# Kernel optimization log

Hardware: AMD Instinct MI355X
Metric: run time of the kernel (lower is better)

Reference implementation:

```python
"""Hybrid bidirectional backbone block for a flow-matching generator over latent tokens.

Four post-norm (DeepNorm) layers. Each layer applies adaLN-modulated token mixing through
four parallel head groups (HGRN2, RWKV-7, gated DeltaNet, mLSTM). The groups share one
combined input projection and one output projection. An adaLN-modulated squared-ReLU MLP
follows. Context tokens form an un-noised prefix processed by the same weights and
modulated by c_ctx. Every latent scan starts from the matching direction's final context
state, and context tokens never read latent tokens.

Inputs:  x (BATCH, SEQ, D_MODEL), c (BATCH, D_MODEL), ctx (BATCH, CTX_LEN, D_MODEL),
         c_ctx (D_MODEL,), and per-layer weights stacked on a leading DEPTH axis.
Output:  latent stream (BATCH, SEQ, D_MODEL).
"""
import math
import jax
import jax.numpy as jnp
from jax import lax
import numpy as np

D_MODEL = 1024
BATCH = 4
SEQ = 4096
DEPTH = 4

GRID_W = 64
CTX_LEN = 256
N_GROUPS = 4
D_MIX = D_MODEL
GROUP_W = D_MIX // N_GROUPS
HEAD_DIM = 64
GROUP_HEADS = GROUP_W // HEAD_DIM
D_FF = 4 * D_MODEL
CHUNK = 64
RWKV_DECAY_RANK = 64
RWKV_AAA_RANK = 64
RWKV_GATE_RANK = 128
GDN_CONV_W = 5
LN_EPS = 1e-5
RWKV_GN_EPS = 64e-5
NORM_EPS = 1e-6
DEEPNORM_ALPHA = (2.0 * DEPTH) ** 0.25
DEEPNORM_BETA = (8.0 * DEPTH) ** -0.25
A_COLS = (GROUP_W, GROUP_W, 2 * GROUP_W, GROUP_W)
B_COLS = (GROUP_W, GROUP_W, GROUP_W, 2 * RWKV_DECAY_RANK, 2 * RWKV_AAA_RANK, RWKV_GATE_RANK)
C_COLS = (3 * GROUP_W, 2 * GROUP_HEADS, 2 * GROUP_HEADS, GROUP_W)
D_COLS = (3 * GROUP_W, 2 * GROUP_HEADS, 2 * GROUP_HEADS, GROUP_W)
GROUP_COLS = (sum(A_COLS), sum(B_COLS), sum(C_COLS), sum(D_COLS))
D_IN = sum(GROUP_COLS)


def split_cols(t, widths):
    offsets = [int(o) for o in np.cumsum(widths)[:-1]]
    return jnp.split(t, offsets, axis=-1)


def layer_norm(t, g, b):
    tf = t.astype(jnp.float32)
    mu = jnp.mean(tf, -1, keepdims=True)
    var = jnp.mean(jnp.square(tf - mu), -1, keepdims=True)
    return ((tf - mu) * lax.rsqrt(var + LN_EPS) * g + b).astype(t.dtype)


def modulate(t, shift, scale):
    return t * (1 + scale) + shift


def squared_relu_mlp(h, w1, w2):
    return jnp.square(jax.nn.relu(h @ w1)) @ w2


def to_col_major(t):
    bsz, n, ch = t.shape
    rows = n // GRID_W
    return t.reshape(bsz, rows, GRID_W, ch).transpose(0, 2, 1, 3).reshape(bsz, n, ch)


def from_col_major(t):
    bsz, n, ch = t.shape
    rows = n // GRID_W
    return t.reshape(bsz, GRID_W, rows, ch).transpose(0, 2, 1, 3).reshape(bsz, n, ch)


def split_heads(t):
    return t.reshape(t.shape[:-1] + (GROUP_HEADS, HEAD_DIM))


def heads(t):
    return jnp.swapaxes(split_heads(t), -2, -3)


def unheads(t):
    t = jnp.swapaxes(t, -2, -3)
    return t.reshape(t.shape[:-2] + (GROUP_W,))


def head_scalars(t):
    return jnp.swapaxes(t, -1, -2)


def l2_normalize(t):
    return t * lax.rsqrt(jnp.sum(t * t, -1, keepdims=True) + 1e-12)


def head_l2(t):
    return l2_normalize(split_heads(t)).reshape(t.shape)


def head_rms_norm(t, g):
    th = split_heads(t)
    th = th * lax.rsqrt(jnp.mean(th * th, -1, keepdims=True) + NORM_EPS)
    return th.reshape(t.shape) * g


def group_norm(t, g, b):
    mu = jnp.mean(t, -1, keepdims=True)
    var = jnp.mean(jnp.square(t - mu), -1, keepdims=True)
    tn = (t - mu) * lax.rsqrt(var + RWKV_GN_EPS)
    return tn.reshape(t.shape[:-2] + (GROUP_W,)) * g + b


def dir_shared(t):
    return jnp.stack([t, jnp.flip(t, axis=1)])


def dir_own(t):
    fwd, bwd = jnp.split(t, 2, axis=-1)
    return jnp.stack([fwd, jnp.flip(bwd, axis=1)])


def dir_sum(t):
    return t[0] + jnp.flip(t[1], axis=1)


def to_chunks(t, axis):
    n = t.shape[axis]
    t = t.reshape(t.shape[:axis] + (n // CHUNK, CHUNK) + t.shape[axis + 1:])
    return jnp.moveaxis(t, axis, 0)


def from_chunks(t):
    t = jnp.moveaxis(t, 0, -3)
    return t.reshape(t.shape[:-3] + (t.shape[-3] * t.shape[-2], t.shape[-1]))


def token_shift(t, mu):
    pad = jnp.pad(t, ((0, 0), (1, 1), (0, 0)))
    return t + mu * (0.5 * (pad[:, :-2] + pad[:, 2:]) - t)


def depthwise_conv(t, w):
    k = w.shape[0]
    return lax.conv_general_dilated(t, w.astype(t.dtype)[:, None, :], window_strides=(1,),
                                    padding=[(k // 2, k // 2)],
                                    dimension_numbers=('NWC', 'WIO', 'NWC'),
                                    feature_group_count=t.shape[-1])


def chunk_gla(q, k, v, log_f, s0):
    """S_t = diag(f_t) S_{t-1} + k_t v_t^T, o_t = S_t^T q_t.
    q, k, log_f (..., N, dk); v (..., N, dv); s0 (..., dk, dv)."""
    causal = jnp.tril(jnp.ones((CHUNK, CHUNK), bool))[:, :, None]

    def step(s, inp):
        qc, kc, vc, lfc = inp
        cum = jnp.cumsum(lfc, axis=-2)
        rel = cum[..., :, None, :] - cum[..., None, :, :]
        decay = jnp.exp(jnp.where(causal, rel, -jnp.inf))
        scores = jnp.einsum('...ik,...ijk,...jk->...ij', qc, decay, kc)
        o = (jnp.einsum('...ik,...kv->...iv', qc * jnp.exp(cum), s)
             + jnp.einsum('...ij,...jv->...iv', scores, vc))
        last = cum[..., -1:, :]
        s = (jnp.exp(last[..., 0, :])[..., :, None] * s
             + jnp.einsum('...jk,...jv->...kv', kc * jnp.exp(last - cum), vc))
        return s, o

    xs = tuple(to_chunks(t, t.ndim - 2) for t in (q, k, v, log_f))
    s, o = lax.scan(step, s0, xs)
    return from_chunks(o), s


def chunk_gated_delta(q, k, v, beta, log_a, s0):
    """S_t = a_t (I - b_t k_t k_t^T) S_{t-1} + b_t k_t v_t^T, o_t = S_t^T q_t (WY form per chunk).
    q, k (..., N, dk); v (..., N, dv); beta, log_a (..., N); s0 (..., dk, dv)."""
    eye = jnp.eye(CHUNK, dtype=jnp.float32)
    incl = jnp.tril(jnp.ones((CHUNK, CHUNK), bool))
    strict = jnp.tril(jnp.ones((CHUNK, CHUNK), bool), -1)

    def step(s, inp):
        qc, kc, vc, bc, lac = inp
        cum = jnp.cumsum(lac, axis=-1)
        gam = jnp.exp(jnp.where(incl, cum[..., :, None] - cum[..., None, :], -jnp.inf))
        kb = kc * bc[..., None]
        m = eye + jnp.where(strict, jnp.einsum('...id,...jd->...ij', kb, kc) * gam, 0.0)
        rhs = jnp.concatenate([vc * bc[..., None], kb * jnp.exp(cum)[..., None]], axis=-1)
        sol = lax.linalg.triangular_solve(m, rhs, left_side=True, lower=True, unit_diagonal=True)
        u, w = sol[..., :HEAD_DIM], sol[..., HEAD_DIM:]
        v_new = u - jnp.einsum('...ik,...kv->...iv', w, s)
        attn = jnp.einsum('...id,...jd->...ij', qc, kc) * gam
        o = (jnp.einsum('...ik,...kv->...iv', qc * jnp.exp(cum)[..., None], s)
             + jnp.einsum('...ij,...jv->...iv', attn, v_new))
        last = cum[..., -1:]
        s = (jnp.exp(last)[..., None] * s
             + jnp.einsum('...jk,...jv->...kv', kc * jnp.exp(last - cum)[..., None], v_new))
        return s, o

    xs = (to_chunks(q, q.ndim - 2), to_chunks(k, k.ndim - 2), to_chunks(v, v.ndim - 2),
          to_chunks(beta, beta.ndim - 1), to_chunks(log_a, log_a.ndim - 1))
    s, o = lax.scan(step, s0, xs)
    return from_chunks(o), s


def chunk_mlstm(q, k, v, log_i, log_f, state):
    """Stabilised mLSTM: C_t = f C + i k v^T, n_t = f n + i k, h_t = (C_t^T q_t) / max(|n_t.q_t|, exp(-m_t)).
    q, k (..., N, dk); v (..., N, dv); log_i, log_f (..., N); state (C, n, m)."""
    incl = jnp.tril(jnp.ones((CHUNK, CHUNK), bool))

    def step(carry, inp):
        cmat, nvec, m = carry
        qc, kc, vc, lic, lfc = inp
        b = jnp.cumsum(lfc, axis=-1)
        dlog = jnp.where(incl, b[..., :, None] - b[..., None, :] + lic[..., None, :], -jnp.inf)
        inter = b + m[..., None]
        m_i = jnp.maximum(inter, jnp.max(dlog, -1))
        dw = jnp.exp(dlog - m_i[..., None])
        iw = jnp.exp(inter - m_i)
        sc = jnp.einsum('...id,...jd->...ij', qc, kc) * dw
        num = (iw[..., None] * jnp.einsum('...ik,...kv->...iv', qc, cmat)
               + jnp.einsum('...ij,...jv->...iv', sc, vc))
        den = iw * jnp.einsum('...ik,...k->...i', qc, nvec) + jnp.sum(sc, -1)
        h = num / jnp.maximum(jnp.abs(den), jnp.exp(-m_i))[..., None]
        bl = b[..., -1]
        src = bl[..., None] - b + lic
        m_new = jnp.maximum(bl + m, jnp.max(src, -1))
        carry_w = jnp.exp(bl + m - m_new)
        wj = jnp.exp(src - m_new[..., None])
        cmat = carry_w[..., None, None] * cmat + jnp.einsum('...jk,...jv->...kv', kc * wj[..., None], vc)
        nvec = carry_w[..., None] * nvec + jnp.einsum('...jk,...j->...k', kc, wj)
        return (cmat, nvec, m_new), h

    xs = (to_chunks(q, q.ndim - 2), to_chunks(k, k.ndim - 2), to_chunks(v, v.ndim - 2),
          to_chunks(log_i, log_i.ndim - 1), to_chunks(log_f, log_f.ndim - 1))
    state, h = lax.scan(step, state, xs)
    return from_chunks(h), state


def rwkv7_scan(r, decay, k, v, kk, a, s0):
    """S_t = S_{t-1} (diag(w_t) - kk_t^T (kk_t * a_t)) + v_t k_t^T, o_t = S_t r_t.
    inputs (2, B, N, H, HD); s0 (2, B, H, dv, dk)."""
    def step(s, inp):
        rt, wt, kt, vt, kkt, at = inp
        sa = jnp.einsum('...vk,...k->...v', s, kkt)
        s = (s * wt[..., None, :] - sa[..., :, None] * (kkt * at)[..., None, :]
             + vt[..., :, None] * kt[..., None, :])
        return s, jnp.einsum('...vk,...k->...v', s, rt)

    xs = tuple(jnp.moveaxis(t, 2, 0) for t in (r, decay, k, v, kk, a))
    s, o = lax.scan(step, s0, xs)
    return jnp.moveaxis(o, 0, 2), s


def hgrn2_mixer(cols_ctx, cols_lat, gamma, layer, norm_g):
    lb_cum = jnp.cumsum(jax.nn.softmax(gamma.astype(jnp.float32), axis=0), axis=0)
    lb = (lb_cum[layer] - lb_cum[0])[:, None, None, :]

    def prep(cols):
        q, i, f, g = split_cols(cols.astype(jnp.float32), A_COLS)
        log_f = jnp.logaddexp(jnp.log(lb), jnp.log1p(-lb) + jax.nn.log_sigmoid(dir_own(f)))
        k = -jnp.expm1(log_f)
        return (heads(dir_shared(q)), heads(k), heads(dir_shared(i)), heads(log_f)), g

    def finish(o, g):
        return head_rms_norm(dir_sum(unheads(o)), norm_g) * jax.nn.silu(g)

    xs_ctx, g_ctx = prep(cols_ctx)
    s0 = jnp.zeros((2, cols_ctx.shape[0], GROUP_HEADS, HEAD_DIM, HEAD_DIM), jnp.float32)
    o_ctx, s_ctx = chunk_gla(*xs_ctx, s0)
    xs_lat, g_lat = prep(cols_lat)
    o_lat, _ = chunk_gla(*xs_lat, s_ctx)
    return finish(o_ctx, g_ctx), finish(o_lat, g_lat)


def rwkv7_mixer(cols_ctx, cols_lat, mu, w0, w2, a0, a2, g2, k_k, k_a, r_k, ln_g, ln_b):
    def prep(cols):
        cols = token_shift(cols.astype(jnp.float32), mu)
        r, k, v, wd, ad, gd = split_cols(cols, B_COLS)
        w = -jax.nn.softplus(-(w0[:, None, None, :] + jnp.einsum('dbnr,drc->dbnc', jnp.tanh(dir_own(wd)), w2))) - 0.5
        decay = jnp.exp(-jnp.exp(w))
        a = jax.nn.sigmoid(a0[:, None, None, :] + jnp.einsum('dbnr,drc->dbnc', dir_own(ad), a2))
        kk = l2_normalize(split_heads(k * k_k))
        k_dir = dir_shared(k) * (1 + (a - 1) * k_a)
        gate = jax.nn.sigmoid(gd) @ g2
        xs = (split_heads(dir_shared(r)), split_heads(decay), split_heads(k_dir),
              split_heads(dir_shared(v)), dir_shared(kk), split_heads(a))
        return xs, gate

    def finish(o, xs, gate):
        r2, _, k2, v2, _, _ = xs
        bonus = jnp.sum(r2 * k2 * r_k, -1, keepdims=True) * v2
        y = group_norm(dir_sum(o), ln_g, ln_b) + dir_sum(bonus).reshape(gate.shape)
        return y * gate

    xs_ctx, g_ctx = prep(cols_ctx)
    s0 = jnp.zeros((2, cols_ctx.shape[0], GROUP_HEADS, HEAD_DIM, HEAD_DIM), jnp.float32)
    o_ctx, s_ctx = rwkv7_scan(*xs_ctx, s0)
    xs_lat, g_lat = prep(cols_lat)
    o_lat, _ = rwkv7_scan(*xs_lat, s_ctx)
    return finish(o_ctx, xs_ctx, g_ctx), finish(o_lat, xs_lat, g_lat)


def gated_deltanet_mixer(cols_ctx, cols_lat, conv_w, a_log, dt_bias, norm_g):
    def prep(cols):
        qkv, beta, alpha, g = split_cols(cols.astype(jnp.float32), C_COLS)
        q, k, v = jnp.split(jax.nn.silu(depthwise_conv(qkv, conv_w)), 3, axis=-1)
        q = head_l2(q) * HEAD_DIM ** -0.5
        k = head_l2(k)
        beta = jax.nn.sigmoid(dir_own(beta))
        log_a = -jnp.exp(a_log)[:, None, None, :] * jax.nn.softplus(dir_own(alpha) + dt_bias[:, None, None, :])
        xs = (heads(dir_shared(q)), heads(dir_shared(k)), heads(dir_shared(v)),
              head_scalars(beta), head_scalars(log_a))
        return xs, g

    def finish(o, g):
        return head_rms_norm(dir_sum(unheads(o)), norm_g) * jax.nn.silu(g)

    xs_ctx, g_ctx = prep(cols_ctx)
    s0 = jnp.zeros((2, cols_ctx.shape[0], GROUP_HEADS, HEAD_DIM, HEAD_DIM), jnp.float32)
    o_ctx, s_ctx = chunk_gated_delta(*xs_ctx, s0)
    xs_lat, g_lat = prep(cols_lat)
    o_lat, _ = chunk_gated_delta(*xs_lat, s_ctx)
    return finish(o_ctx, g_ctx), finish(o_lat, g_lat)


def mlstm_mixer(cols_ctx, cols_lat, i_bias, f_bias, norm_g):
    def prep(cols):
        qkv, ig, fg, og = split_cols(cols.astype(jnp.float32), D_COLS)
        q, k, v = jnp.split(qkv, 3, axis=-1)
        k = k * HEAD_DIM ** -0.5
        log_i = dir_own(ig) + i_bias[:, None, None, :]
        log_f = jax.nn.log_sigmoid(dir_own(fg) + f_bias[:, None, None, :])
        xs = (heads(dir_shared(q)), heads(dir_shared(k)), heads(dir_shared(v)),
              head_scalars(log_i), head_scalars(log_f))
        return xs, og

    def finish(h, og):
        return head_rms_norm(dir_sum(unheads(h)), norm_g) * jax.nn.sigmoid(og)

    xs_ctx, o_gate_ctx = prep(cols_ctx)
    bsz = cols_ctx.shape[0]
    state0 = (jnp.zeros((2, bsz, GROUP_HEADS, HEAD_DIM, HEAD_DIM), jnp.float32),
              jnp.zeros((2, bsz, GROUP_HEADS, HEAD_DIM), jnp.float32),
              jnp.zeros((2, bsz, GROUP_HEADS), jnp.float32))
    h_ctx, state_ctx = chunk_mlstm(*xs_ctx, state0)
    xs_lat, o_gate_lat = prep(cols_lat)
    h_lat, _ = chunk_mlstm(*xs_lat, state_ctx)
    return finish(h_ctx, o_gate_ctx), finish(h_lat, o_gate_lat)


def setup_inputs(seed: int = 0) -> dict:
    key = jax.random.key(seed)
    keys = iter(jax.random.split(key, 40))

    def nrm(shape, scale):
        return scale * jax.random.normal(next(keys), shape, jnp.float32)

    def uni(shape, lo, hi):
        return jax.random.uniform(next(keys), shape, jnp.float32, lo, hi)

    D, G, H, L = D_MODEL, GROUP_W, GROUP_HEADS, DEPTH
    dt = jnp.exp(uni((L, 2, H), math.log(1e-3), math.log(1e-1)))
    return {
        "x": nrm((BATCH, SEQ, D), 1.0),
        "c": nrm((BATCH, D), 1.0),
        "ctx": nrm((BATCH, CTX_LEN, D), 1.0),
        "c_ctx": nrm((D,), 1.0),
        "ada_w": nrm((L, D, 6 * D), 0.5 * D ** -0.5),
        "ada_b": nrm((L, 6 * D), 0.02),
        "w_in": nrm((L, D, D_IN), D ** -0.5),
        "w_out": nrm((L, D_MIX, D), DEEPNORM_BETA * D_MIX ** -0.5),
        "ln1_g": 1.0 + nrm((L, D), 0.05),
        "ln1_b": nrm((L, D), 0.02),
        "ln2_g": 1.0 + nrm((L, D), 0.05),
        "ln2_b": nrm((L, D), 0.02),
        "mlp_w1": nrm((L, D, D_FF), D ** -0.5),
        "mlp_w2": nrm((L, D_FF, D), DEEPNORM_BETA * D_FF ** -0.5),
        "hgrn_gamma": nrm((L, 2, G), 1.0),
        "hgrn_norm_g": 1.0 + nrm((L, G), 0.05),
        "rwkv_mu": uni((L, GROUP_COLS[1]), 0.0, 1.0),
        "rwkv_w0": nrm((L, 2, G), 0.5),
        "rwkv_w2": nrm((L, 2, RWKV_DECAY_RANK, G), 0.5 * RWKV_DECAY_RANK ** -0.5),
        "rwkv_a0": nrm((L, 2, G), 0.5),
        "rwkv_a2": nrm((L, 2, RWKV_AAA_RANK, G), 0.5 * RWKV_AAA_RANK ** -0.5),
        "rwkv_g2": nrm((L, RWKV_GATE_RANK, G), RWKV_GATE_RANK ** -0.5),
        "rwkv_k_k": 1.0 + nrm((L, G), 0.05),
        "rwkv_k_a": 1.0 + nrm((L, G), 0.05),
        "rwkv_r_k": nrm((L, H, HEAD_DIM), 0.1),
        "rwkv_ln_g": 1.0 + nrm((L, G), 0.05),
        "rwkv_ln_b": nrm((L, G), 0.02),
        "gdn_conv": nrm((L, GDN_CONV_W, 3 * G), GDN_CONV_W ** -0.5),
        "gdn_a_log": jnp.log(uni((L, 2, H), 1.0, 16.0)),
        "gdn_dt_bias": dt + jnp.log(-jnp.expm1(-dt)),
        "gdn_norm_g": 1.0 + nrm((L, G), 0.05),
        "mlstm_i_bias": nrm((L, 2, H), 0.1),
        "mlstm_f_bias": 3.0 + nrm((L, 2, H), 0.5),
        "mlstm_norm_g": 1.0 + nrm((L, G), 0.05),
    }


def reference(x, c, ctx, c_ctx, ada_w, ada_b, w_in, w_out, ln1_g, ln1_b, ln2_g, ln2_b,
              mlp_w1, mlp_w2, hgrn_gamma, hgrn_norm_g, rwkv_mu, rwkv_w0, rwkv_w2, rwkv_a0,
              rwkv_a2, rwkv_g2, rwkv_k_k, rwkv_k_a, rwkv_r_k, rwkv_ln_g, rwkv_ln_b, gdn_conv,
              gdn_a_log, gdn_dt_bias, gdn_norm_g, mlstm_i_bias, mlstm_f_bias, mlstm_norm_g):
    for layer in range(DEPTH):
        last = layer == DEPTH - 1
        mod_lat = jnp.split((jax.nn.silu(c) @ ada_w[layer] + ada_b[layer])[:, None, :], 6, axis=-1)
        mod_ctx = jnp.split((jax.nn.silu(c_ctx) @ ada_w[layer] + ada_b[layer])[None, None, :], 6, axis=-1)
        h_lat = modulate(x, mod_lat[0], mod_lat[1])
        h_ctx = modulate(ctx, mod_ctx[0], mod_ctx[1])
        p_ctx = split_cols(h_ctx @ w_in[layer], GROUP_COLS)
        p_lat = split_cols(h_lat @ w_in[layer], GROUP_COLS)
        odd = layer % 2 == 1
        col_major = (odd, odd, not odd, not odd)
        p_lat = [to_col_major(t) if cm else t for t, cm in zip(p_lat, col_major)]
        outs = [
            hgrn2_mixer(p_ctx[0], p_lat[0], hgrn_gamma, layer, hgrn_norm_g[layer]),
            rwkv7_mixer(p_ctx[1], p_lat[1], rwkv_mu[layer], rwkv_w0[layer], rwkv_w2[layer],
                        rwkv_a0[layer], rwkv_a2[layer], rwkv_g2[layer], rwkv_k_k[layer],
                        rwkv_k_a[layer], rwkv_r_k[layer], rwkv_ln_g[layer], rwkv_ln_b[layer]),
            gated_deltanet_mixer(p_ctx[2], p_lat[2], gdn_conv[layer], gdn_a_log[layer],
                                 gdn_dt_bias[layer], gdn_norm_g[layer]),
            mlstm_mixer(p_ctx[3], p_lat[3], mlstm_i_bias[layer], mlstm_f_bias[layer],
                        mlstm_norm_g[layer]),
        ]
        y_lat = jnp.concatenate([from_col_major(o[1]) if cm else o[1] for o, cm in zip(outs, col_major)], axis=-1)
        y_lat = y_lat.astype(x.dtype) @ w_out[layer]
        x = layer_norm(DEEPNORM_ALPHA * x + mod_lat[2] * y_lat, ln1_g[layer], ln1_b[layer])
        y_mlp = squared_relu_mlp(modulate(x, mod_lat[3], mod_lat[4]), mlp_w1[layer], mlp_w2[layer])
        x = layer_norm(DEEPNORM_ALPHA * x + mod_lat[5] * y_mlp, ln2_g[layer], ln2_b[layer])
        if not last:
            y_ctx = jnp.concatenate([o[0] for o in outs], axis=-1).astype(ctx.dtype) @ w_out[layer]
            ctx = layer_norm(DEEPNORM_ALPHA * ctx + mod_ctx[2] * y_ctx, ln1_g[layer], ln1_b[layer])
            y_mlp_ctx = squared_relu_mlp(modulate(ctx, mod_ctx[3], mod_ctx[4]), mlp_w1[layer], mlp_w2[layer])
            ctx = layer_norm(DEEPNORM_ALPHA * ctx + mod_ctx[5] * y_mlp_ctx, ln2_g[layer], ln2_b[layer])
    return x
```

## Files before the change

### kernel.hip

```cpp
#include <hip/hip_runtime.h>
#include <hip/hip_cooperative_groups.h>
#include <cstdio>
namespace cg = cooperative_groups;

#define LAS __attribute__((address_space(3)))
typedef unsigned short bf16_t;
typedef short bf16x8 __attribute__((ext_vector_type(8)));
typedef float f32x4 __attribute__((ext_vector_type(4)));
typedef unsigned u32x4 __attribute__((ext_vector_type(4)));
typedef unsigned u32x2 __attribute__((ext_vector_type(2)));

constexpr int NTOK = 17408, NLAT = 16384, DM = 1024, LDP = 4608, DIN = 4512, DFF = 4096, NLAYER = 4;
constexpr int NCHUNK = 272, XCD_BAR_WORDS_C = 3456;
constexpr float ALPHA = 1.681792830507429f;
enum { I_X = 0, I_C, I_CTX, I_CCTX, I_ADAW, I_ADAB, I_WIN, I_WOUT, I_LN1G, I_LN1B, I_LN2G, I_LN2B, I_W1, I_W2, I_HGAMMA, I_HNORM,
       I_RMU, I_RW0, I_RW2, I_RA0, I_RA2, I_RG2, I_RKK, I_RKA, I_RRK, I_RLNG, I_RLNB, I_GCONV, I_GALOG, I_GDT, I_GNORM, I_MIB, I_MFB, I_MNORM };
constexpr size_t al256(size_t x) { return (x + 255) & ~(size_t)255; }
constexpr size_t OFF_XC = 0;
constexpr size_t OFF_MOD = OFF_XC + (size_t)1024 * 1024 * 4;
constexpr size_t OFF_LB = OFF_MOD + al256((size_t)NLAYER * 5 * 6144 * 4);
constexpr size_t OFF_GS = OFF_LB + al256((size_t)NLAYER * 2 * 256 * 4);
constexpr size_t OFF_WIN = OFF_GS + al256((size_t)NTOK * 16 * 4);
constexpr size_t OFF_WOUT = OFF_WIN + (size_t)LDP * 1024 * 2;
constexpr size_t OFF_W1 = OFF_WOUT + (size_t)1024 * 1024 * 2;
constexpr size_t OFF_W2 = OFF_W1 + (size_t)4096 * 1024 * 2;
constexpr size_t OFF_WC = OFF_W2 + (size_t)4096 * 1024 * 2;
constexpr size_t OFF_P = OFF_WC + al256((size_t)1280 * 384 * 2);
constexpr size_t OFF_O = OFF_P + (size_t)NTOK * LDP * 2;
constexpr size_t OFF_RP = OFF_O + (size_t)2 * NTOK * 1024 * 2;
constexpr size_t OFF_GP = OFF_RP + (size_t)NTOK * 2304 * 2;
constexpr size_t WS_END = OFF_GP + (size_t)NTOK * 768 * 2;
constexpr size_t OFF_BAR = WS_END, WS_END2 = OFF_BAR + (size_t)XCD_BAR_WORDS_C * 4;
constexpr size_t OFF_YMIX = OFF_O, OFF_U = OFF_O, OFF_MODP = OFF_O, OFF_HA = OFF_O + (size_t)NTOK * 1024 * 2, OFF_HID = OFF_P;

struct KP { const float* in[34]; float* out; unsigned char* ws; };

__device__ __forceinline__ float bf2f(unsigned short b) { return __uint_as_float(((unsigned)b) << 16); }
__device__ __forceinline__ float bflo(unsigned u) { return __uint_as_float(u << 16); }
__device__ __forceinline__ float bfhi(unsigned u) { return __uint_as_float(u & 0xffff0000u); }
__device__ __forceinline__ unsigned cvt_pk_bf16(float lo, float hi) { unsigned r; asm volatile("v_cvt_pk_bf16_f32 %0, %1, %2" : "=v"(r) : "v"(lo), "v"(hi)); return r; }
__device__ __forceinline__ unsigned short f2bf(float f) { return (unsigned short)(cvt_pk_bf16(f, 0.f) & 0xffffu); }
template <int CTRL> __device__ __forceinline__ float dppf(float x) { return __builtin_bit_cast(float, __builtin_amdgcn_mov_dpp(__builtin_bit_cast(int, x), CTRL, 0xf, 0xf, true)); }
__device__ __forceinline__ float allred16(float x) { x += dppf<0x128>(x); x += dppf<0x124>(x); x += dppf<0x4E>(x); x += dppf<0xB1>(x); return x; }
__device__ __forceinline__ float allred64(float x) { x = allred16(x); x += __shfl_xor(x, 16); x += __shfl_xor(x, 32); return x; }
__device__ __forceinline__ float sigmoidf_(float x) { return 1.0f / (1.0f + __expf(-x)); }
__device__ __forceinline__ float siluf_(float x) { return x / (1.0f + __expf(-x)); }
__device__ __forceinline__ float softplusf_(float x) { return fmaxf(x, 0.f) + __logf(1.0f + __expf(-fabsf(x))); }
__device__ __forceinline__ int otid() { int t = threadIdx.x; asm volatile("" : "+v"(t)); return t; }
__device__ __forceinline__ float* xrow(const KP& p, int row) { return row < NLAT ? p.out + (size_t)row * DM : (float*)(p.ws + OFF_XC) + (size_t)(row - NLAT) * DM; }
__device__ __forceinline__ int cmperm(int n) { return ((n & 63) << 6) | (n >> 6); }
__device__ __forceinline__ int seq_row(int s, int d, int b, int cm) {
  if (s < 256) { const int p = d ? 255 - s : s; return NLAT + b * 256 + p; }
  const int q = s - 256, p = d ? 4095 - q : q; return b * 4096 + (cm ? cmperm(p) : p);
}
__device__ __forceinline__ int nbr_row(int r, int cm, int dp) {
  if (r >= NLAT) { const int q = r - NLAT, b = q >> 8, p = (q & 255) + dp; return (p < 0 || p > 255) ? -1 : NLAT + b * 256 + p; }
  const int b = r >> 12, n = r & 4095; int p = (cm ? cmperm(n) : n) + dp; if (p < 0 || p > 4095) return -1;
  return b * 4096 + (cm ? cmperm(p) : p);
}
__device__ __forceinline__ void unpack4(u32x2 u, float (&f)[4]) { f[0] = bflo(u.x); f[1] = bfhi(u.x); f[2] = bflo(u.y); f[3] = bfhi(u.y); }
__device__ __forceinline__ u32x2 pack4(const float (&f)[4]) { u32x2 u; u.x = cvt_pk_bf16(f[0], f[1]); u.y = cvt_pk_bf16(f[2], f[3]); return u; }


#define XB_TMO      128
#define XB_XCNT(j)  (256  + 64 * (j))
#define XB_XSUB(j)  (1280 + 64 * (j))
#define XB_XGEN(j)  (2304 + 64 * (j))
#define XB_TOP      3328
#define XB_TOPGEN   3392
#define XCD_BAR_WORDS 3456
#define XB_SPIN_CAP (1u << 18)
__device__ __forceinline__ unsigned xb_ld(unsigned* p)              { return __hip_atomic_load(p, __ATOMIC_RELAXED, __HIP_MEMORY_SCOPE_AGENT); }
__device__ __forceinline__ unsigned xb_add(unsigned* p, unsigned v) { return __hip_atomic_fetch_add(p, v, __ATOMIC_RELAXED, __HIP_MEMORY_SCOPE_AGENT); }
__device__ __forceinline__ unsigned xb_xcc_id() { return (unsigned)__builtin_amdgcn_s_getreg((3 << 11) | 20) & 0xFu; }
#define XB_SPIN(cond, bar) do { unsigned _sp = 0; while (cond) { __builtin_amdgcn_s_sleep(1); \
    if ((++_sp & 255u) == 0u) { if (xb_ld(&(bar)[XB_TMO])) break; if (_sp > XB_SPIN_CAP) { atomicAdd(&(bar)[XB_TMO], 1u); break; } } } } while (0)
struct XcdBarrier { unsigned* bar; unsigned x; volatile LAS unsigned* st; };
__device__ __forceinline__ XcdBarrier xcd_barrier_post(unsigned* bar, volatile LAS unsigned* st) {
    XcdBarrier b; b.bar = bar; b.x = xb_xcc_id(); b.st = st;
    if (threadIdx.x == 0) (void)xb_add(&bar[XB_XCNT(b.x)], 1u);
    return b;
}
__device__ __forceinline__ void xcd_barrier_complete(unsigned* bar, unsigned x, unsigned& nloc, unsigned& nx) {
    const unsigned G = gridDim.x * gridDim.y * gridDim.z;
    unsigned sum, cnt, mine, sp = 0u;
    for (;;) {
        sum = 0u; cnt = 0u; mine = 0u;
#pragma unroll
        for (unsigned j = 0; j < 16; ++j) { const unsigned c = xb_ld(&bar[XB_XCNT(j)]); sum += c; cnt += (c > 0u) ? 1u : 0u; mine = (j == x) ? c : mine; }
        if (sum == G) break;
        __builtin_amdgcn_s_sleep(1);
        if ((++sp & 255u) == 0u) { if (xb_ld(&bar[XB_TMO])) break; if (sp > XB_SPIN_CAP) { atomicAdd(&bar[XB_TMO], 1u); break; } }
    }
    nloc = mine > 0u ? mine : 1u; nx = cnt > 0u ? cnt : 1u;
}
__device__ __forceinline__ void xcd_barrier(const XcdBarrier& b) {
    asm volatile("s_waitcnt vmcnt(0)" ::: "memory");
    __syncthreads();
    if (threadIdx.x == 0) {
        unsigned* bar = b.bar;
        __builtin_amdgcn_s_waitcnt(0);
        unsigned nloc = b.st[0], nx = b.st[1];
        if (nloc == 0u) { xcd_barrier_complete(bar, b.x, nloc, nx); b.st[0] = nloc; b.st[1] = nx; }
        const unsigned old = xb_add(&bar[XB_XSUB(b.x)], 1u);
        const unsigned gen = old / nloc;
        if (old + 1u == (gen + 1u) * nloc) {
            __builtin_amdgcn_fence(__ATOMIC_RELEASE, "agent");
            asm volatile("s_waitcnt vmcnt(0)" ::: "memory");
            const unsigned og = xb_add(&bar[XB_TOP], 1u);
            const unsigned tg = og / nx;
            if (og + 1u == (tg + 1u) * nx) xb_add(&bar[XB_TOPGEN], 1u);
            else XB_SPIN(xb_ld(&bar[XB_TOPGEN]) == tg, bar);
            __builtin_amdgcn_fence(__ATOMIC_ACQUIRE, "agent");
            xb_add(&bar[XB_XGEN(b.x)], 1u);
            asm volatile("s_waitcnt vmcnt(0)" ::: "memory");
        } else {
            XB_SPIN(xb_ld(&bar[XB_XGEN(b.x)]) == gen, bar);
            __builtin_amdgcn_fence(__ATOMIC_ACQUIRE, "agent");
            asm volatile("s_waitcnt vmcnt(0)" ::: "memory");
        }
    }
    __syncthreads();
}

namespace pg8 {
constexpr int BM = 256, BK = 64, HALF = 128, HTB = HALF * BK * 2, STAGE_BYTES = 8 * HTB, NXCD = 8, WGM = 8;
__host__ __device__ __forceinline__ int lds_byte(int r, int c) { const int st = (r >> 4) * 2 + (c >> 5), rr = r & 15, cc = c & 31, ob = rr * 64 + cc * 2; return st * 1024 + (ob ^ (((ob >> 9) & 1) << 5)); }
__host__ __device__ __forceinline__ void stage_rc(int b, int& R, int& C) { const int st = b / 1024, sb = b % 1024, swz = sb ^ (((sb >> 9) & 1) << 5); R = (st >> 1) * 16 + swz / 64; C = (st & 1) * 32 + (swz % 64) / 2; }
__host__ __device__ __forceinline__ int perm32(int rho) { const int n = rho >> 4, i = rho & 15; return 8 * (i >> 2) + 4 * n + (i & 3); }
struct Unit { int pm, pn; };
struct Gemm { const bf16_t* A; const bf16_t* Bt; int M, N, K; };
struct StaticOrder {
  int nM, nN, nwg, G, c;
  __device__ void init(int M, int N, int G_, int c_) { nM = M / BM; nN = N / BM; nwg = nM * nN; G = G_; c = c_; }
  __device__ bool next(int i, Unit& u) const {
    const long L = (long)i * G + c; if (L >= nwg) return false;
    int wgid = (int)L; { const int q = nwg / NXCD, r = nwg % NXCD, xcd = wgid % NXCD, off = wgid / NXCD; wgid = (xcd < r ? xcd * (q + 1) : r * (q + 1) + (xcd - r) * q) + off; }
    const int nig = WGM * nN, gid = wgid / nig, fm = gid * WGM, gsz = (nM - fm) < WGM ? (nM - fm) : WGM;
    u.pm = fm + ((wgid % nig) % gsz); u.pn = (wgid % nig) / gsz; return true;
  }
};

template <class Epi>
__device__ __forceinline__ void gemm_phase(LAS unsigned char* lds, const Gemm g, const StaticOrder& S, const Epi& E) {
  const int tid = otid(), wid = __builtin_amdgcn_readfirstlane(tid >> 6), lane = tid & 63, wr = wid >> 2, wc = wid & 3, fr = lane & 15, fq = lane >> 4;
  int K = g.K; asm volatile("" : "+s"(K));
  const int nt = K / BK;
  unsigned voffA[2], voffB[2];
#pragma unroll
  for (int i = 0; i < 2; ++i) { int R, C; stage_rc(tid * 16 + i * 8192, R, C); const int Rb = Epi::PERM ? ((R & ~31) + perm32(R & 31)) : R;
    voffA[i] = (unsigned)(R * K + C) * 2u; voffB[i] = (unsigned)(Rb * K + C) * 2u; }
  const size_t kstep = (size_t)(BK * 2);
  const size_t hstep = (size_t)HALF * K * 2;
  const size_t tstep = 2 * hstep;
  const unsigned ldsw = (unsigned)wid * 1024u;
  const int aoff = lds_byte(wr * 64 + fr, fq * 8), boff = lds_byte(wc * 32 + fr, fq * 8);
#define PG8_SA(b, h) (((b) * 2 + (h)) * HTB)
#define PG8_SB(b, h) ((4 + (b) * 2 + (h)) * HTB)
#define PG8_STAGE(bufoff, gbase, voff) do { _Pragma("unroll") for (int _i = 0; _i < 2; ++_i) \
    __builtin_amdgcn_global_load_lds((const unsigned*)((const char*)(gbase) + (voff)[_i]), (LAS unsigned*)(lds + (bufoff) + ldsw + _i * 8192), 16, 0, 0); } while (0)
#define PG8_LDA(dst, b, h) do { _Pragma("unroll") for (int m = 0; m < 4; ++m) _Pragma("unroll") for (int k = 0; k < 2; ++k) dst[m][k] = *(const LAS bf16x8*)(lds + PG8_SA(b, h) + aoff + m * 2048 + k * 1024); } while (0)
#define PG8_LDB(dst, b, h) do { _Pragma("unroll") for (int n = 0; n < 2; ++n) _Pragma("unroll") for (int k = 0; k < 2; ++k) dst[n][k] = *(const LAS bf16x8*)(lds + PG8_SB(b, h) + boff + n * 2048 + k * 1024); } while (0)
#define PG8_MMA(ai, bj, At, Bt) do { __builtin_amdgcn_s_setprio(1); _Pragma("unroll") for (int m = 0; m < 4; ++m) _Pragma("unroll") for (int n = 0; n < 2; ++n) _Pragma("unroll") for (int k = 0; k < 2; ++k) \
    acc[ai][bj][m][n] = __builtin_amdgcn_mfma_f32_16x16x32_bf16(Bt[n][k], At[m][k], acc[ai][bj][m][n], 0, 0, 0); __builtin_amdgcn_s_setprio(0); } while (0)
#define PG8_WAIT_V(n) asm volatile("s_waitcnt vmcnt(" #n ")" ::: "memory")
#define PG8_WAIT_L(n) asm volatile("s_waitcnt lgkmcnt(" #n ")" ::: "memory")
#define PG8_BAR __builtin_amdgcn_s_barrier()
#define PG8_SCHED __builtin_amdgcn_sched_barrier(0)
  Unit cur, nxt; int ui = 0;
  if (!S.next(0, cur)) return;
  f32x4 acc[2][2][4][2];
#pragma unroll
  for (int a = 0; a < 2; ++a)
#pragma unroll
    for (int b = 0; b < 2; ++b)
#pragma unroll
      for (int m = 0; m < 4; ++m)
#pragma unroll
        for (int n = 0; n < 2; ++n) acc[a][b][m][n] = (f32x4){0.f, 0.f, 0.f, 0.f};
  bf16x8 At[4][2], B0[2][2], B1[2][2];
  const char* cA = (const char*)g.A + (size_t)cur.pm * tstep; const char* cB = (const char*)g.Bt + (size_t)cur.pn * tstep;
  PG8_STAGE(PG8_SB(0, 0), cB, voffB); PG8_STAGE(PG8_SA(0, 0), cA, voffA); PG8_STAGE(PG8_SB(0, 1), cB + hstep, voffB); PG8_STAGE(PG8_SA(0, 1), cA + hstep, voffA);
  if (wr == 1) PG8_BAR;
  PG8_WAIT_V(4); PG8_BAR;
  PG8_STAGE(PG8_SB(1, 0), cB + kstep, voffB); PG8_STAGE(PG8_SA(1, 0), cA + kstep, voffA); PG8_STAGE(PG8_SB(1, 1), cB + hstep + kstep, voffB);
  PG8_WAIT_V(6); PG8_BAR;
  for (;;) {
    const bool has_next = S.next(ui + 1, nxt);
    const char* nA = has_next ? (const char*)g.A + (size_t)nxt.pm * tstep : cA; const char* nB = has_next ? (const char*)g.Bt + (size_t)nxt.pn * tstep : cB;
    for (int t = 0; t < nt; t += 2) {
      const bool last = (t == nt - 2);
      const char* a1 = cA + (size_t)(t + 1) * kstep;
      const char* a2 = last ? nA : cA + (size_t)(t + 2) * kstep; const char* b2 = last ? nB : cB + (size_t)(t + 2) * kstep;
      const char* a3 = a2 + kstep; const char* b3 = b2 + kstep;
      PG8_LDB(B0, 0, 0); PG8_SCHED; PG8_LDA(At, 0, 0); PG8_STAGE(PG8_SA(1, 1), a1 + hstep, voffA);
      PG8_WAIT_L(8); PG8_BAR; PG8_WAIT_L(0); PG8_MMA(0, 0, At, B0); PG8_BAR; PG8_SCHED;
      PG8_LDB(B1, 0, 1); PG8_STAGE(PG8_SB(0, 0), b2, voffB);
      PG8_BAR; PG8_WAIT_L(0); PG8_MMA(0, 1, At, B1); PG8_BAR;
      PG8_LDA(At, 0, 1); PG8_STAGE(PG8_SA(0, 0), a2, voffA);
      PG8_BAR; PG8_WAIT_L(0); PG8_MMA(1, 0, At, B0); PG8_BAR; PG8_SCHED;
      PG8_STAGE(PG8_SB(0, 1), b2 + hstep, voffB);
      PG8_WAIT_V(6); PG8_BAR; PG8_MMA(1, 1, At, B1); PG8_BAR;
      PG8_LDB(B0, 1, 0); PG8_SCHED; PG8_LDA(At, 1, 0); PG8_STAGE(PG8_SA(0, 1), a2 + hstep, voffA);
      PG8_WAIT_L(8); PG8_BAR; PG8_WAIT_L(0); PG8_MMA(0, 0, At, B0); PG8_BAR; PG8_SCHED;
      PG8_LDB(B1, 1, 1); PG8_STAGE(PG8_SB(1, 0), b3, voffB);
      PG8_BAR; PG8_WAIT_L(0); PG8_MMA(0, 1, At, B1); PG8_BAR;
      PG8_LDA(At, 1, 1); PG8_STAGE(PG8_SA(1, 0), a3, voffA);
      PG8_BAR; PG8_WAIT_L(0); PG8_MMA(1, 0, At, B0); PG8_BAR; PG8_SCHED;
      PG8_STAGE(PG8_SB(1, 1), b3 + hstep, voffB);
      PG8_WAIT_V(6); PG8_BAR; PG8_MMA(1, 1, At, B1); PG8_BAR;
    }
    E(acc, cur, wr, wc, fr, fq);
    if (!has_next) break;
#pragma unroll
    for (int a = 0; a < 2; ++a)
#pragma unroll
      for (int b = 0; b < 2; ++b)
#pragma unroll
        for (int m = 0; m < 4; ++m)
#pragma unroll
          for (int n = 0; n < 2; ++n) acc[a][b][m][n] = (f32x4){0.f, 0.f, 0.f, 0.f};
    cur = nxt; cA = nA; cB = nB; ++ui;
  }
  PG8_WAIT_V(0);
  if (wr == 0) PG8_BAR;
  PG8_BAR;
#undef PG8_SA
#undef PG8_SB
#undef PG8_STAGE
#undef PG8_LDA
#undef PG8_LDB
#undef PG8_MMA
#undef PG8_WAIT_V
#undef PG8_WAIT_L
#undef PG8_BAR
#undef PG8_SCHED
}

struct EpiB {
  static constexpr bool PERM = true;
  bf16_t* O; int ldc; int mode; const float* aux0; const float* aux1;
  __device__ __forceinline__ void operator()(const f32x4 (&acc)[2][2][4][2], const Unit& u, int wr, int wc, int fr, int fq) const {
    const int row0 = u.pm * BM + wr * 64 + fr;
    const int cin = wc * 32 + 8 * fq;
    const int col0 = (mode == 2 ? 1024 : 0) + u.pn * BM + cin;
    const bool special = (mode == 0) ? (u.pn == 2 || u.pn == 3) : (mode == 2 ? (u.pn < 4) : false);
    const float* auxp = nullptr;
    if (mode == 0) auxp = aux0 + ((u.pn - 2) & 1) * 256 + cin;
    if (mode == 2) auxp = (u.pn < 2 ? aux0 : aux1) + (u.pn & 1) * 256 + cin;
#pragma unroll
    for (int ai = 0; ai < 2; ++ai)
#pragma unroll
      for (int m = 0; m < 4; ++m) {
        bf16_t* rowp = O + (size_t)(row0 + ai * HALF + m * 16) * ldc + col0;
#pragma unroll
        for (int bj = 0; bj < 2; ++bj) {
          float v[8];
#pragma unroll
          for (int j = 0; j < 4; ++j) { v[j] = acc[ai][bj][m][0][j]; v[4 + j] = acc[ai][bj][m][1][j]; }
          if (mode == 1) {
#pragma unroll
            for (int j = 0; j < 8; ++j) { const float r = fmaxf(v[j], 0.f); v[j] = r * r; }
          } else if (special) {
            const f32x4 x0 = *(const f32x4*)(auxp + bj * HALF), x1 = *(const f32x4*)(auxp + bj * HALF + 4);
            if (mode == 0) {
#pragma unroll
              for (int j = 0; j < 4; ++j) { v[j] = (1.0f - x0[j]) / (1.0f + __expf(v[j])); v[4 + j] = (1.0f - x1[j]) / (1.0f + __expf(v[4 + j])); }
            } else {
#pragma unroll
              for (int j = 0; j < 4; ++j) { v[j] += x0[j]; v[4 + j] += x1[j]; }
            }
          }
          u32x4 w; w.x = cvt_pk_bf16(v[0], v[1]); w.y = cvt_pk_bf16(v[2], v[3]); w.z = cvt_pk_bf16(v[4], v[5]); w.w = cvt_pk_bf16(v[6], v[7]);
          *(u32x4*)(rowp + bj * HALF) = w;
        }
      }
  }
};
struct EpiR {
  static constexpr bool PERM = false;
  float* xlat; float* xctx; const float* gate;
  __device__ __forceinline__ void operator()(const f32x4 (&acc)[2][2][4][2], const Unit& u, int wr, int wc, int fr, int fq) const {
    const int row0 = u.pm * BM + wr * 64 + fr, col0 = u.pn * BM + wc * 32 + 4 * fq;
    const int b5 = (u.pm < 64) ? (u.pm >> 4) : 4;
    f32x4 gv[2][2];
#pragma unroll
    for (int bj = 0; bj < 2; ++bj)
#pragma unroll
      for (int n = 0; n < 2; ++n) gv[bj][n] = *(const f32x4*)(gate + (size_t)b5 * 6144 + col0 + bj * HALF + n * 16);
#pragma unroll
    for (int ai = 0; ai < 2; ++ai)
#pragma unroll
      for (int m = 0; m < 4; ++m) {
        const int row = row0 + ai * HALF + m * 16;
        float* rowp = (row < NLAT ? xlat + (size_t)row * DM : xctx + (size_t)(row - NLAT) * DM) + col0;
#pragma unroll
        for (int bj = 0; bj < 2; ++bj)
#pragma unroll
          for (int n = 0; n < 2; ++n) { f32x4 xv = *(f32x4*)(rowp + bj * HALF + n * 16); xv = xv * ALPHA + gv[bj][n] * acc[ai][bj][m][n]; *(f32x4*)(rowp + bj * HALF + n * 16) = xv; }
      }
  }
};
}

__device__ __forceinline__ void phase_convert_weights(const KP& p, int layer, float* tile  ) {
  const int tid = otid();
  bf16_t* dWIN = (bf16_t*)(p.ws + OFF_WIN); bf16_t* dWOUT = (bf16_t*)(p.ws + OFF_WOUT); bf16_t* dW1 = (bf16_t*)(p.ws + OFF_W1); bf16_t* dW2 = (bf16_t*)(p.ws + OFF_W2);
  for (int T = blockIdx.x; T < 3456; T += gridDim.x) {
    const float* src; bf16_t* dst; int K, N, t;
    if (T < 1152) { t = T; src = p.in[I_WIN] + (size_t)layer * 1024 * DIN; dst = dWIN; K = 1024; N = DIN; }
    else if (T < 1408) { t = T - 1152; src = p.in[I_WOUT] + (size_t)layer * 1024 * 1024; dst = dWOUT; K = 1024; N = 1024; }
    else if (T < 2432) { t = T - 1408; src = p.in[I_W1] + (size_t)layer * 1024 * DFF; dst = dW1; K = 1024; N = DFF; }
    else { t = T - 2432; src = p.in[I_W2] + (size_t)layer * DFF * 1024; dst = dW2; K = DFF; N = 1024; }
    const int nk = K / 64, tk = t % nk, tn = t / nk;
    { const int j = tid & 63, i0 = tid >> 6;
#pragma unroll
      for (int ii = 0; ii < 8; ++ii) { const int i = i0 + ii * 8; const int n = tn * 64 + j; tile[i * 65 + j] = (n < N) ? src[(size_t)(tk * 64 + i) * N + n] : 0.f; } }
    __syncthreads();
    { const int i2 = (tid & 31) * 2, j0 = tid >> 5;
#pragma unroll
      for (int jj = 0; jj < 4; ++jj) { const int j = j0 + jj * 16; *(unsigned*)(dst + (size_t)(tn * 64 + j) * K + tk * 64 + i2) = cvt_pk_bf16(tile[i2 * 65 + j], tile[(i2 + 1) * 65 + j]); } }
    __syncthreads();
  }
  bf16_t* dWC = (bf16_t*)(p.ws + OFF_WC);
  const float* w2 = p.in[I_RW2] + (size_t)layer * 2 * 64 * 256; const float* a2 = p.in[I_RA2] + (size_t)layer * 2 * 64 * 256; const float* g2 = p.in[I_RG2] + (size_t)layer * 128 * 256;
  for (int idx = blockIdx.x * 512 + tid; idx < 1280 * 384; idx += gridDim.x * 512) {
    const int n = idx / 384, kk = idx % 384, seg = n >> 8, c = n & 255; float v = 0.f;
    if (seg < 2) { if ((kk >> 6) == seg) v = w2[((size_t)seg * 64 + (kk & 63)) * 256 + c]; }
    else if (seg < 4) { if ((kk >> 6) == seg) v = a2[((size_t)(seg - 2) * 64 + (kk & 63)) * 256 + c]; }
    else { if (kk >= 256) v = g2[(size_t)(kk - 256) * 256 + c]; }
    dWC[idx] = f2bf(v);
  }
}

__device__ __forceinline__ void phase_modulate(const KP& p, int layer) {
  const int tid_ = otid(), lane = tid_ & 63, wave = tid_ >> 6;
  const float* mod = (const float*)(p.ws + OFF_MOD) + (size_t)layer * 5 * 6144;
  bf16_t* HA = (bf16_t*)(p.ws + OFF_HA);
  for (int row = blockIdx.x * 8 + wave; row < NTOK; row += gridDim.x * 8) {
    const float* xr = xrow(p, row); const int b5 = row < NLAT ? row >> 12 : 4; const float* mb = mod + (size_t)b5 * 6144;
#pragma unroll
    for (int q = 0; q < 4; ++q) { const int c = q * 256 + lane * 4; const f32x4 xv = *(const f32x4*)(xr + c), sh = *(const f32x4*)(mb + c), sc = *(const f32x4*)(mb + 1024 + c);
      float y[4];
#pragma unroll
      for (int j = 0; j < 4; ++j) y[j] = xv[j] * (1.0f + sc[j]) + sh[j];
      *(u32x2*)(HA + (size_t)row * DM + c) = pack4(y); }
  }
}

__device__ __forceinline__ void phase_ln(const KP& p, const float* g, const float* bta, const float* mod_next, int sh_off, int nrows) {
  const int tid_ = otid(), lane = tid_ & 63, wave = tid_ >> 6;
  bf16_t* HA = (bf16_t*)(p.ws + OFF_HA);
  for (int row = blockIdx.x * 8 + wave; row < nrows; row += gridDim.x * 8) {
    float* xr = xrow(p, row); const int b5 = row < NLAT ? row >> 12 : 4;
    f32x4 v[4]; float s = 0.f;
#pragma unroll
    for (int q = 0; q < 4; ++q) { v[q] = *(const f32x4*)(xr + q * 256 + lane * 4); s += v[q][0] + v[q][1] + v[q][2] + v[q][3]; }
    const float mu = allred64(s) * (1.0f / 1024.0f);
    float s2 = 0.f;
#pragma unroll
    for (int q = 0; q < 4; ++q)
#pragma unroll
      for (int j = 0; j < 4; ++j) { v[q][j] -= mu; s2 += v[q][j] * v[q][j]; }
    const float rstd = rsqrtf(allred64(s2) * (1.0f / 1024.0f) + 1e-5f);
#pragma unroll
    for (int q = 0; q < 4; ++q) { const int c = q * 256 + lane * 4; const f32x4 gg = *(const f32x4*)(g + c), bb = *(const f32x4*)(bta + c);
      f32x4 y;
#pragma unroll
      for (int j = 0; j < 4; ++j) y[j] = v[q][j] * rstd * gg[j] + bb[j];
      *(f32x4*)(xr + c) = y;
      if (mod_next) { const float* mb = mod_next + (size_t)b5 * 6144 + sh_off; const f32x4 sh = *(const f32x4*)(mb + c), sc = *(const f32x4*)(mb + 1024 + c);
        float h[4];
#pragma unroll
        for (int j = 0; j < 4; ++j) h[j] = y[j] * (1.0f + sc[j]) + sh[j];
        *(u32x2*)(HA + (size_t)row * DM + c) = pack4(h); } }
  }
}

__device__ __forceinline__ void phase_prep(const KP& p, int layer) {
  const int tid_ = otid(), lane = tid_ & 63, wave = tid_ >> 6;
  const int odd = layer & 1, cmB = odd, cmC = !odd;
  const bf16_t* P = (const bf16_t*)(p.ws + OFF_P); bf16_t* RP = (bf16_t*)(p.ws + OFF_RP); bf16_t* GP = (bf16_t*)(p.ws + OFF_GP); bf16_t* U = (bf16_t*)(p.ws + OFF_U);
  float* GS = (float*)(p.ws + OFF_GS);
  const float* mu = p.in[I_RMU] + (size_t)layer * 1152; const float* k_k = p.in[I_RKK] + (size_t)layer * 256;
  const float* conv = p.in[I_GCONV] + (size_t)layer * 5 * 768;
  for (int row = blockIdx.x * 8 + wave; row < NTOK; row += gridDim.x * 8) {
    { const int rm = nbr_row(row, cmB, -1), rp = nbr_row(row, cmB, +1);
      const bf16_t* b0 = P + (size_t)row * LDP + 1280; const bf16_t* bm = rm >= 0 ? P + (size_t)rm * LDP + 1280 : nullptr; const bf16_t* bp = rp >= 0 ? P + (size_t)rp * LDP + 1280 : nullptr;
#pragma unroll
      for (int seg = 0; seg < 3; ++seg) { const int c = seg * 256 + lane * 4; float x0[4], xm[4] = {0.f, 0.f, 0.f, 0.f}, xp[4] = {0.f, 0.f, 0.f, 0.f}, y[4];
        unpack4(*(const u32x2*)(b0 + c), x0); if (bm) unpack4(*(const u32x2*)(bm + c), xm); if (bp) unpack4(*(const u32x2*)(bp + c), xp);
        const f32x4 m4 = *(const f32x4*)(mu + c);
#pragma unroll
        for (int j = 0; j < 4; ++j) y[j] = x0[j] + m4[j] * (0.5f * (xm[j] + xp[j]) - x0[j]);
        *(u32x2*)(RP + (size_t)row * 2304 + c) = pack4(y);
        if (seg == 1) { const f32x4 kk4 = *(const f32x4*)(k_k + lane * 4); float t[4], ss = 0.f;
#pragma unroll
          for (int j = 0; j < 4; ++j) { t[j] = y[j] * kk4[j]; ss += t[j] * t[j]; }
          const float rn = rsqrtf(allred16(ss) + 1e-12f);
#pragma unroll
          for (int j = 0; j < 4; ++j) t[j] *= rn;
          *(u32x2*)(RP + (size_t)row * 2304 + 768 + lane * 4) = pack4(t); } }
#pragma unroll
      for (int seg = 0; seg < 3; ++seg) { const int c = 768 + seg * 128 + lane * 2;
        const unsigned u0 = *(const unsigned*)(b0 + c), um = bm ? *(const unsigned*)(bm + c) : 0u, up = bp ? *(const unsigned*)(bp + c) : 0u;
        float y0 = bflo(u0), y1 = bfhi(u0);
        y0 = y0 + mu[c] * (0.5f * (bflo(um) + bflo(up)) - y0); y1 = y1 + mu[c + 1] * (0.5f * (bfhi(um) + bfhi(up)) - y1);
        if (seg == 0) { y0 = tanhf(y0); y1 = tanhf(y1); } else if (seg == 2) { y0 = sigmoidf_(y0); y1 = sigmoidf_(y1); }
        *(unsigned*)(U + (size_t)row * 384 + seg * 128 + lane * 2) = cvt_pk_bf16(y0, y1); } }
    { const bf16_t* br[5];
#pragma unroll
      for (int j = 0; j < 5; ++j) { const int rj = (j == 2) ? row : nbr_row(row, cmC, j - 2); br[j] = rj >= 0 ? P + (size_t)rj * LDP + 2432 : nullptr; }
#pragma unroll
      for (int seg = 0; seg < 3; ++seg) { const int c = seg * 256 + lane * 4; float a[4] = {0.f, 0.f, 0.f, 0.f};
#pragma unroll
        for (int j = 0; j < 5; ++j) if (br[j]) { float xv[4]; unpack4(*(const u32x2*)(br[j] + c), xv); const f32x4 w4 = *(const f32x4*)(conv + j * 768 + c);
#pragma unroll
          for (int e = 0; e < 4; ++e) a[e] += xv[e] * w4[e]; }
        float ss = 0.f;
#pragma unroll
        for (int e = 0; e < 4; ++e) { a[e] = siluf_(a[e]); ss += a[e] * a[e]; }
        if (seg < 2) { const float rn = rsqrtf(allred16(ss) + 1e-12f) * (seg == 0 ? 0.125f : 1.0f);
#pragma unroll
          for (int e = 0; e < 4; ++e) a[e] *= rn; }
        *(u32x2*)(GP + (size_t)row * 768 + c) = pack4(a); }
      if (lane < 16) { const int dh = lane & 7; float val;
        if (lane < 8) val = sigmoidf_(bf2f(P[(size_t)row * LDP + 3200 + dh]));
        else { const float la = -__expf(p.in[I_GALOG][layer * 8 + dh]) * softplusf_(bf2f(P[(size_t)row * LDP + 3208 + dh]) + p.in[I_GDT][layer * 8 + dh]); val = __expf(la); }
        GS[(size_t)row * 16 + lane] = val; } }
  }
}

__device__ __forceinline__ void phase_finish(const KP& p, int layer, int nrows) {
  const int tid_ = otid(), lane = tid_ & 63, wave = tid_ >> 6;
  const bf16_t* P = (const bf16_t*)(p.ws + OFF_P); const bf16_t* RP = (const bf16_t*)(p.ws + OFF_RP);
  bf16_t* O0 = (bf16_t*)(p.ws + OFF_O); const bf16_t* O1 = O0 + (size_t)NTOK * 1024;
  const float* hn = p.in[I_HNORM] + layer * 256; const float* gn = p.in[I_GNORM] + layer * 256; const float* mn = p.in[I_MNORM] + layer * 256;
  const float* lng = p.in[I_RLNG] + layer * 256; const float* lnb = p.in[I_RLNB] + layer * 256; const float* k_a = p.in[I_RKA] + layer * 256; const float* r_k = p.in[I_RRK] + layer * 256;
  const int c = lane * 4;
  for (int row = blockIdx.x * 8 + wave; row < nrows; row += gridDim.x * 8) {
    float o[4][4];
#pragma unroll
    for (int g = 0; g < 4; ++g) { float a[4], b[4]; unpack4(*(const u32x2*)(O0 + (size_t)row * 1024 + g * 256 + c), a); unpack4(*(const u32x2*)(O1 + (size_t)row * 1024 + g * 256 + c), b);
#pragma unroll
      for (int j = 0; j < 4; ++j) o[g][j] = a[j] + b[j]; }
    const bf16_t* pr = P + (size_t)row * LDP; const bf16_t* rr = RP + (size_t)row * 2304;
#pragma unroll
    for (int g = 0; g < 4; ++g) { if (g == 1) continue;
      float ss = 0.f;
#pragma unroll
      for (int j = 0; j < 4; ++j) ss += o[g][j] * o[g][j];
      const float rn = rsqrtf(allred16(ss) * (1.0f / 64.0f) + 1e-6f);
      const float* ng = g == 0 ? hn : (g == 2 ? gn : mn); const int gcol = g == 0 ? 1024 : (g == 2 ? 3216 : 4256);
      float gt[4]; unpack4(*(const u32x2*)(pr + gcol + c), gt); const f32x4 n4 = *(const f32x4*)(ng + c);
      float y[4];
#pragma unroll
      for (int j = 0; j < 4; ++j) y[j] = o[g][j] * rn * n4[j] * (g == 3 ? sigmoidf_(gt[j]) : siluf_(gt[j]));
      *(u32x2*)(O0 + (size_t)row * 1024 + g * 256 + c) = pack4(y); }
    { float s = o[1][0] + o[1][1] + o[1][2] + o[1][3];
      const float mu = allred16(s) * (1.0f / 64.0f); float s2 = 0.f;
#pragma unroll
      for (int j = 0; j < 4; ++j) { o[1][j] -= mu; s2 += o[1][j] * o[1][j]; }
      const float rstd = rsqrtf(allred16(s2) * (1.0f / 64.0f) + 64e-5f);
      float r4[4], k4[4], v4[4], af[4], ab[4], gt[4];
      unpack4(*(const u32x2*)(rr + c), r4); unpack4(*(const u32x2*)(rr + 256 + c), k4); unpack4(*(const u32x2*)(rr + 512 + c), v4);
      unpack4(*(const u32x2*)(rr + 1536 + c), af); unpack4(*(const u32x2*)(rr + 1792 + c), ab); unpack4(*(const u32x2*)(rr + 2048 + c), gt);
      const f32x4 ka4 = *(const f32x4*)(k_a + c), rk4 = *(const f32x4*)(r_k + c), g4 = *(const f32x4*)(lng + c), b4 = *(const f32x4*)(lnb + c);
      float bs = 0.f;
#pragma unroll
      for (int j = 0; j < 4; ++j) { const float a0 = sigmoidf_(af[j]), a1 = sigmoidf_(ab[j]); bs += r4[j] * k4[j] * rk4[j] * ((1.0f + (a0 - 1.0f) * ka4[j]) + (1.0f + (a1 - 1.0f) * ka4[j])); }
      bs = allred16(bs);
      float y[4];
#pragma unroll
      for (int j = 0; j < 4; ++j) y[j] = (o[1][j] * rstd * g4[j] + b4[j] + bs * v4[j]) * gt[j];
      *(u32x2*)(O0 + (size_t)row * 1024 + 256 + c) = pack4(y); }
  }
}

struct ScanRegs { u32x2 r[5]; unsigned short rv; unsigned short s0, s1; };

__device__ __forceinline__ void scan_load(ScanRegs& R, int mixer, int chunk, int d, int b, int h, int rq, int cm, int lt, const KP& p) {
  if (chunk > NCHUNK - 1) chunk = NCHUNK - 1;
  const int st = lt >> 4, cq = lt & 15;
  const int row = seq_row(chunk * 16 + st, d, b, cm);
  const bf16_t* P = (const bf16_t*)(p.ws + OFF_P);
  if (mixer == 0) { const bf16_t* base = P + (size_t)row * LDP;
    R.r[0] = *(const u32x2*)(base + 512 + d * 256 + h * 64 + cq * 4); R.r[1] = *(const u32x2*)(base + h * 64 + cq * 4); R.rv = base[256 + h * 64 + rq * 16 + cq]; }
  else if (mixer == 1) { const bf16_t* base = (const bf16_t*)(p.ws + OFF_RP) + (size_t)row * 2304 + h * 64 + cq * 4;
    R.r[0] = *(const u32x2*)(base + 1024 + d * 256); R.r[1] = *(const u32x2*)(base + 1536 + d * 256); R.r[2] = *(const u32x2*)(base + 256); R.r[3] = *(const u32x2*)(base + 768); R.r[4] = *(const u32x2*)(base);
    R.rv = ((const bf16_t*)(p.ws + OFF_RP))[(size_t)row * 2304 + 512 + h * 64 + rq * 16 + cq]; }
  else if (mixer == 2) { const bf16_t* base = (const bf16_t*)(p.ws + OFF_GP) + (size_t)row * 768;
    R.r[0] = *(const u32x2*)(base + 256 + h * 64 + cq * 4); R.r[1] = *(const u32x2*)(base + h * 64 + cq * 4); R.rv = base[512 + h * 64 + rq * 16 + cq];
    if (cq == 0) { const float* gs = (const float*)(p.ws + OFF_GS) + (size_t)row * 16; R.r[2].x = __float_as_uint(gs[8 + d * 4 + h]); R.r[2].y = __float_as_uint(gs[d * 4 + h]); } }
  else { const bf16_t* base = P + (size_t)row * LDP + 3472;
    R.r[0] = *(const u32x2*)(base + 256 + h * 64 + cq * 4); R.r[1] = *(const u32x2*)(base + h * 64 + cq * 4); R.rv = base[512 + h * 64 + rq * 16 + cq];
    if (cq == 0) { R.s0 = base[768 + d * 4 + h]; R.s1 = base[776 + d * 4 + h]; } }
}
__device__ __forceinline__ void scan_stage(const ScanRegs& R, LAS float* buf, int mixer, int lt, const float (&ka)[4], float ib, float fb) {
  const int st = lt >> 4, cq = lt & 15; LAS float* v0 = buf + st * 64 + cq * 4;
  float a[4], b[4];
  if (mixer == 0) { unpack4(R.r[0], a); unpack4(R.r[1], b);
    *(LAS f32x4*)(v0) = (f32x4){1.0f - a[0], 1.0f - a[1], 1.0f - a[2], 1.0f - a[3]}; *(LAS f32x4*)(v0 + 1024) = (f32x4){a[0], a[1], a[2], a[3]}; *(LAS f32x4*)(v0 + 2048) = (f32x4){b[0], b[1], b[2], b[3]}; }
  else if (mixer == 1) { float wl[4], aa[4], k[4], kk[4], r[4]; unpack4(R.r[0], wl); unpack4(R.r[1], aa); unpack4(R.r[2], k); unpack4(R.r[3], kk); unpack4(R.r[4], r);
    #pragma unroll
    for (int j = 0; j < 4; ++j) { wl[j] = __expf(-__expf(-softplusf_(-wl[j]) - 0.5f)); aa[j] = sigmoidf_(aa[j]); }
    *(LAS f32x4*)(v0) = (f32x4){wl[0], wl[1], wl[2], wl[3]};
    *(LAS f32x4*)(v0 + 1024) = (f32x4){kk[0] * aa[0], kk[1] * aa[1], kk[2] * aa[2], kk[3] * aa[3]};
    *(LAS f32x4*)(v0 + 2048) = (f32x4){k[0] * (1.0f + (aa[0] - 1.0f) * ka[0]), k[1] * (1.0f + (aa[1] - 1.0f) * ka[1]), k[2] * (1.0f + (aa[2] - 1.0f) * ka[2]), k[3] * (1.0f + (aa[3] - 1.0f) * ka[3])};
    *(LAS f32x4*)(v0 + 3072) = (f32x4){kk[0], kk[1], kk[2], kk[3]}; *(LAS f32x4*)(v0 + 4096) = (f32x4){r[0], r[1], r[2], r[3]}; }
  else if (mixer == 2) { unpack4(R.r[0], a); unpack4(R.r[1], b);
    *(LAS f32x4*)(v0) = (f32x4){a[0], a[1], a[2], a[3]}; *(LAS f32x4*)(v0 + 1024) = (f32x4){b[0], b[1], b[2], b[3]};
    if (cq == 0) { buf[5376 + st] = __uint_as_float(R.r[2].x); buf[5392 + st] = __uint_as_float(R.r[2].y); } }
  else { unpack4(R.r[0], a); unpack4(R.r[1], b);
    *(LAS f32x4*)(v0) = (f32x4){a[0] * 0.125f, a[1] * 0.125f, a[2] * 0.125f, a[3] * 0.125f}; *(LAS f32x4*)(v0 + 1024) = (f32x4){b[0], b[1], b[2], b[3]};
    if (cq == 0) { buf[5376 + st] = sigmoidf_(bf2f(R.s1) + fb); buf[5392 + st] = __expf(bf2f(R.s0) + ib); } }
  buf[5120 + lt] = bf2f(R.rv);
}
template <int NV> struct StepV { f32x4 v[NV]; float rv, s0, s1; };
template <int NV, bool SC> __device__ __forceinline__ void ld_step(StepV<NV>& S, const LAS float* vb, const LAS float* buf, int t, int rw) {
#pragma unroll
  for (int i = 0; i < NV; ++i) S.v[i] = *(const LAS f32x4*)(vb + i * 1024 + t * 64);
  S.rv = buf[5120 + t * 16 + rw];
  if (SC) { S.s0 = buf[5376 + t]; S.s1 = buf[5392 + t]; } else { S.s0 = 0.f; S.s1 = 0.f; }
}
template <int MIX, int NV> __device__ __forceinline__ void scan_step(const StepV<NV>& c, float (&s)[4], float (&n)[4], float& myo, int kq, int t) {
  float o;
  if (MIX == 0) { const f32x4 f = c.v[0], k = c.v[1], q = c.v[2]; const float vj = c.rv; o = 0.f;
#pragma unroll
    for (int i = 0; i < 4; ++i) { s[i] = f[i] * s[i] + k[i] * vj; o += q[i] * s[i]; }
    o = allred16(o);
  } else if (MIX == 1) { const f32x4 w = c.v[0], kka = c.v[1], kd = c.v[2], kk = c.v[3], r = c.v[4]; const float vj = c.rv;
    float sa = 0.f;
#pragma unroll
    for (int i = 0; i < 4; ++i) sa += s[i] * kk[i];
    sa = allred16(sa); o = 0.f;
#pragma unroll
    for (int i = 0; i < 4; ++i) { s[i] = s[i] * w[i] + (vj * kd[i] - sa * kka[i]); o += s[i] * r[i]; }
    o = allred16(o);
  } else if (MIX == 2) { const f32x4 k = c.v[0], q = c.v[1]; const float vj = c.rv, a = c.s0, bt = c.s1;
    float u = 0.f;
#pragma unroll
    for (int i = 0; i < 4; ++i) u += k[i] * s[i];
    u = allred16(u) * a; const float cc = bt * (vj - u); o = 0.f;
#pragma unroll
    for (int i = 0; i < 4; ++i) { s[i] = a * s[i] + cc * k[i]; o += q[i] * s[i]; }
    o = allred16(o);
  } else { const f32x4 k = c.v[0], q = c.v[1]; const float vj = c.rv, f = c.s0, ig = c.s1;
    const float iv = ig * vj; float num = 0.f, den = 0.f;
#pragma unroll
    for (int i = 0; i < 4; ++i) { s[i] = f * s[i] + iv * k[i]; n[i] = f * n[i] + ig * k[i]; num += q[i] * s[i]; den += q[i] * n[i]; }
    num = allred16(num); den = allred16(den);
    o = num / fmaxf(fabsf(den), 1.0f);
  }
  myo = (kq == t) ? o : myo;
}
template <int MIX, int NV, bool SC> __device__ __forceinline__ float scan_chunk(const LAS float* buf, int lt, float (&s)[4], float (&n)[4]) {
  const int rw = lt >> 4, kq = lt & 15; float myo = 0.f;
  const LAS float* vb = buf + kq * 4;
  StepV<NV> A, B; ld_step<NV, SC>(A, vb, buf, 0, rw);
#pragma unroll 1
  for (int t = 0; t < 16; t += 2) {
    ld_step<NV, SC>(B, vb, buf, t + 1, rw); scan_step<MIX, NV>(A, s, n, myo, kq, t);
    ld_step<NV, SC>(A, vb, buf, t + 2, rw); scan_step<MIX, NV>(B, s, n, myo, kq, t + 1);
  }
  return myo;
}
__device__ __forceinline__ float scan_compute(const LAS float* buf, int mixer, int lt, float (&s)[4], float (&n)[4]) {
  if (mixer == 0) return scan_chunk<0, 3, false>(buf, lt, s, n);
  if (mixer == 1) return scan_chunk<1, 5, false>(buf, lt, s, n);
  if (mixer == 2) return scan_chunk<2, 2, true>(buf, lt, s, n);
  return scan_chunk<3, 2, true>(buf, lt, s, n);
}

__device__ __forceinline__ void phase_scan(const KP& p, int layer, LAS float* lds) {
  const int tid = otid(), half = tid >> 8, lt = tid & 255;
  const int odd = layer & 1;
  LAS float* hb = lds + half * (2 * 5632);
  bf16_t* O = (bf16_t*)(p.ws + OFF_O);
  for (int pair = blockIdx.x; pair < 256; pair += gridDim.x) {
    const int item = half * 256 + pair, sub = item & 127;
#ifdef FORCE_MIXER
    const int mixer = FORCE_MIXER;
#else
    const int mixer = __builtin_amdgcn_readfirstlane(item >> 7);
#endif
    const int d = sub >> 6, b = (sub >> 4) & 3, h = (sub >> 2) & 3, rq = sub & 3;
    const int cm = (mixer < 2) ? odd : !odd;
    float ka[4] = {0.f, 0.f, 0.f, 0.f}, ib = 0.f, fb = 0.f;
    if (mixer == 1) { const float* k_a = p.in[I_RKA] + layer * 256 + h * 64 + (lt & 15) * 4; ka[0] = k_a[0]; ka[1] = k_a[1]; ka[2] = k_a[2]; ka[3] = k_a[3]; }
    if (mixer == 3) { ib = p.in[I_MIB][layer * 8 + d * 4 + h]; fb = p.in[I_MFB][layer * 8 + d * 4 + h]; }
    float s[4] = {0.f, 0.f, 0.f, 0.f}, n[4] = {0.f, 0.f, 0.f, 0.f};
    ScanRegs RA, RB;
    scan_load(RA, mixer, 0, d, b, h, rq, cm, lt, p); scan_load(RB, mixer, 1, d, b, h, rq, cm, lt, p);
    scan_stage(RA, hb, mixer, lt, ka, ib, fb);
    scan_load(RA, mixer, 2, d, b, h, rq, cm, lt, p);
    __syncthreads();
    bf16_t* Od = O + (size_t)d * NTOK * 1024 + mixer * 256 + h * 64 + rq * 16 + (lt >> 4);
    for (int c = 0; c < NCHUNK; c += 2) {
      scan_stage(RB, hb + 5632, mixer, lt, ka, ib, fb);
      scan_load(RB, mixer, c + 3, d, b, h, rq, cm, lt, p);
      { const float o = scan_compute(hb, mixer, lt, s, n); Od[(size_t)seq_row(c * 16 + (lt & 15), d, b, cm) * 1024] = f2bf(o); }
      __syncthreads();
      scan_stage(RA, hb, mixer, lt, ka, ib, fb);
      scan_load(RA, mixer, c + 4, d, b, h, rq, cm, lt, p);
      { const float o = scan_compute(hb + 5632, mixer, lt, s, n); Od[(size_t)seq_row((c + 1) * 16 + (lt & 15), d, b, cm) * 1024] = f2bf(o); }
      __syncthreads();
    }
  }
}

#ifndef PH_MASK
#define PH_MASK 0xFFFF
#endif
__global__ void __launch_bounds__(512, 2) mega(KP p) {
  extern __shared__ __attribute__((aligned(16))) unsigned char shm[];
  cg::grid_group grid = cg::this_grid();
  LAS unsigned char* lds = (LAS unsigned char*)shm;
  float* ldsf = (float*)shm;
  const int tid = threadIdx.x, gtid = blockIdx.x * 512 + tid, gsz = gridDim.x * 512;
  float* MOD = (float*)(p.ws + OFF_MOD);
  volatile LAS unsigned* bst = (volatile LAS unsigned*)(lds + pg8::STAGE_BYTES);
  if (tid < 2) bst[tid] = 0u;
  __syncthreads();
  const XcdBarrier xb = xcd_barrier_post((unsigned*)(p.ws + OFF_BAR), bst);

  { const f32x4* xs = (const f32x4*)p.in[I_X]; f32x4* xd = (f32x4*)p.out;
    for (int i = gtid; i < NLAT * DM / 4; i += gsz) xd[i] = xs[i];
    const f32x4* cs = (const f32x4*)p.in[I_CTX]; f32x4* cd = (f32x4*)(p.ws + OFF_XC);
    for (int i = gtid; i < 1024 * DM / 4; i += gsz) cd[i] = cs[i];
    for (int i = tid; i < 5 * 1024; i += 512) { const float cv = i < 4096 ? p.in[I_C][i] : p.in[I_CCTX][i - 4096]; ldsf[i] = siluf_(cv); }
    __syncthreads();
    float* MODP = (float*)(p.ws + OFF_MODP);
    for (int g = gtid; g < NLAYER * 8 * 6144; g += gsz) { const int col = g % 6144, ks = (g / 6144) & 7, l = g / (6144 * 8);
      const float* w = p.in[I_ADAW] + ((size_t)l * 1024 + ks * 128) * 6144 + col; float a[5] = {0.f, 0.f, 0.f, 0.f, 0.f};
      for (int k = 0; k < 128; ++k) { const float wv = w[(size_t)k * 6144];
#pragma unroll
        for (int b = 0; b < 5; ++b) a[b] += ldsf[b * 1024 + ks * 128 + k] * wv; }
#pragma unroll
      for (int b = 0; b < 5; ++b) MODP[(((size_t)ks * NLAYER + l) * 5 + b) * 6144 + col] = a[b]; }
    if (gtid < 512) { const int dc = gtid; const float* gm = p.in[I_HGAMMA]; float e[4], mx = -1e30f, sum = 0.f;
      for (int l = 0; l < 4; ++l) mx = fmaxf(mx, gm[l * 512 + dc]);
      for (int l = 0; l < 4; ++l) { e[l] = __expf(gm[l * 512 + dc] - mx); sum += e[l]; }
      float* LB = (float*)(p.ws + OFF_LB); float cum = 0.f; LB[dc] = 0.f;
      for (int l = 1; l < 4; ++l) { cum += e[l] / sum; LB[l * 512 + dc] = cum; } }
    __syncthreads();
    phase_convert_weights(p, 0, ldsf);
  }
  grid.sync();
  { const float* MODP = (const float*)(p.ws + OFF_MODP);
    for (int i = gtid; i < NLAYER * 5 * 6144; i += gsz) { const int col = i % 6144, l = i / (5 * 6144); float a = p.in[I_ADAB][l * 6144 + col];
#pragma unroll
      for (int ks = 0; ks < 8; ++ks) a += MODP[(size_t)ks * NLAYER * 5 * 6144 + i];
      MOD[i] = a; } }
  xcd_barrier(xb);
  phase_modulate(p, 0);
  xcd_barrier(xb);

  for (int layer = 0; layer < NLAYER; ++layer) {
    const bool lastl = (layer == NLAYER - 1);
    const float* modl = MOD + (size_t)layer * 5 * 6144;
    pg8::StaticOrder S;
    if (PH_MASK & 1) { pg8::Gemm g{(const bf16_t*)(p.ws + OFF_HA), (const bf16_t*)(p.ws + OFF_WIN), NTOK, LDP, 1024};
      pg8::EpiB E{(bf16_t*)(p.ws + OFF_P), LDP, 0, (const float*)(p.ws + OFF_LB) + layer * 512, nullptr};
      S.init(g.M, g.N, gridDim.x, blockIdx.x); pg8::gemm_phase(lds, g, S, E); }
    xcd_barrier(xb);
    if (PH_MASK & 2) phase_prep(p, layer);
    xcd_barrier(xb);
    if (PH_MASK & 4) { pg8::Gemm g{(const bf16_t*)(p.ws + OFF_U), (const bf16_t*)(p.ws + OFF_WC), NTOK, 1280, 384};
      pg8::EpiB E{(bf16_t*)(p.ws + OFF_RP), 2304, 2, p.in[I_RW0] + layer * 512, p.in[I_RA0] + layer * 512};
      S.init(g.M, g.N, gridDim.x, blockIdx.x); pg8::gemm_phase(lds, g, S, E); }
    xcd_barrier(xb);
    if (PH_MASK & 8) phase_scan(p, layer, (LAS float*)lds);
    xcd_barrier(xb);
    const int nrows = lastl ? NLAT : NTOK;
    if (PH_MASK & 16) phase_finish(p, layer, nrows);
    xcd_barrier(xb);
    if (PH_MASK & 32) { pg8::Gemm g{(const bf16_t*)(p.ws + OFF_YMIX), (const bf16_t*)(p.ws + OFF_WOUT), nrows, 1024, 1024};
      pg8::EpiR E{p.out, (float*)(p.ws + OFF_XC), modl + 2 * 1024};
      S.init(g.M, g.N, gridDim.x, blockIdx.x); pg8::gemm_phase(lds, g, S, E); }
    xcd_barrier(xb);
    phase_ln(p, p.in[I_LN1G] + layer * 1024, p.in[I_LN1B] + layer * 1024, modl, 3 * 1024, nrows);
    xcd_barrier(xb);
    if (PH_MASK & 64) { pg8::Gemm g{(const bf16_t*)(p.ws + OFF_HA), (const bf16_t*)(p.ws + OFF_W1), nrows, DFF, 1024};
      pg8::EpiB E{(bf16_t*)(p.ws + OFF_HID), DFF, 1, nullptr, nullptr};
      S.init(g.M, g.N, gridDim.x, blockIdx.x); pg8::gemm_phase(lds, g, S, E); }
    xcd_barrier(xb);
    if (PH_MASK & 128) { pg8::Gemm g{(const bf16_t*)(p.ws + OFF_HID), (const bf16_t*)(p.ws + OFF_W2), nrows, 1024, DFF};
      pg8::EpiR E{p.out, (float*)(p.ws + OFF_XC), modl + 5 * 1024};
      S.init(g.M, g.N, gridDim.x, blockIdx.x); pg8::gemm_phase(lds, g, S, E); }
    xcd_barrier(xb);
    phase_ln(p, p.in[I_LN2G] + layer * 1024, p.in[I_LN2B] + layer * 1024, lastl ? nullptr : modl + 5 * 6144, 0, nrows);
    if (!lastl) { __syncthreads(); phase_convert_weights(p, layer + 1, ldsf); xcd_barrier(xb); }
  }
}

extern "C" void kernel_launch(void* const* d_in, const int* in_sizes, int n_in, void* d_out, int out_size, void* d_ws, size_t ws_size, hipStream_t stream) {
  constexpr size_t kLds = pg8::STAGE_BYTES + 16;
  static int grid = 0;
  if (!grid) {
    int dev = 0, cus = 0, per_cu = 0;
    hipGetDevice(&dev);
    hipDeviceGetAttribute(&cus, hipDeviceAttributeMultiprocessorCount, dev);
    hipFuncSetAttribute((const void*)mega, hipFuncAttributeMaxDynamicSharedMemorySize, (int)kLds);
    hipOccupancyMaxActiveBlocksPerMultiprocessor(&per_cu, (const void*)mega, 512, kLds);
    if (per_cu < 1) per_cu = 1;
    grid = cus * per_cu;
    if (grid > 256) grid = 256;
    if (ws_size < WS_END2 || n_in != 34) { fprintf(stderr, "kernel_launch: workspace %zu < %zu or n_in %d != 34\n", ws_size, (size_t)WS_END2, n_in); grid = -1; }
  }
  if (grid < 0) return;
  hipMemsetAsync((unsigned char*)d_ws + OFF_BAR, 0, (size_t)XCD_BAR_WORDS * 4, stream);
  KP p{};
  for (int i = 0; i < 34; ++i) p.in[i] = (const float*)d_in[i];
  p.out = (float*)d_out; p.ws = (unsigned char*)d_ws;
  void* args[] = {&p};
  hipError_t e = hipLaunchCooperativeKernel((const void*)mega, dim3(grid), dim3(512), args, kLds, stream);
  if (e != hipSuccess) fprintf(stderr, "cooperative launch failed: %s (grid %d)\n", hipGetErrorString(e), grid);
}
```

Baseline: 8.237 ms.

## Split-K context GEMMs into partial buffers and restructure scan into producer/consumer waves

Context rows of the w_out and w2 GEMMs now run as a separate split-K GEMM with four K-slices. Each slice writes gated fp32 partials to a new workspace buffer, and the partials are summed inside the following layernorm. This replaces partial 256-row tiles riding along with the latent GEMM. The scan phase is also reworked: one half of the block loads and stages chunks into LDS while the other half computes, and each compute thread now handles two value columns (paired loads, packed bf16 stores) instead of splitting items across block halves. This adds workspace, extra partial-sum traffic and a heavier per-thread scan state, and the scan now uses 256 items with single-producer staging.

```diff
diff --git a/kernel.hip b/kernel.hip
--- a/kernel.hip
+++ b/kernel.hip
@@ -30,7 +30,7 @@
 constexpr size_t OFF_RP = OFF_O + (size_t)2 * NTOK * 1024 * 2;
 constexpr size_t OFF_GP = OFF_RP + (size_t)NTOK * 2304 * 2;
 constexpr size_t WS_END = OFF_GP + (size_t)NTOK * 768 * 2;
-constexpr size_t OFF_BAR = WS_END, WS_END2 = OFF_BAR + (size_t)XCD_BAR_WORDS_C * 4;
+constexpr size_t OFF_BAR = WS_END, OFF_YC = al256(OFF_BAR + (size_t)XCD_BAR_WORDS_C * 4), WS_END2 = OFF_YC + (size_t)4 * 1024 * 1024 * 4;
 constexpr size_t OFF_YMIX = OFF_O, OFF_U = OFF_O, OFF_MODP = OFF_O, OFF_HA = OFF_O + (size_t)NTOK * 1024 * 2, OFF_HID = OFF_P;
 
 struct KP { const float* in[34]; float* out; unsigned char* ws; };
@@ -128,14 +128,15 @@
 __host__ __device__ __forceinline__ int lds_byte(int r, int c) { const int st = (r >> 4) * 2 + (c >> 5), rr = r & 15, cc = c & 31, ob = rr * 64 + cc * 2; return st * 1024 + (ob ^ (((ob >> 9) & 1) << 5)); }
 __host__ __device__ __forceinline__ void stage_rc(int b, int& R, int& C) { const int st = b / 1024, sb = b % 1024, swz = sb ^ (((sb >> 9) & 1) << 5); R = (st >> 1) * 16 + swz / 64; C = (st & 1) * 32 + (swz % 64) / 2; }
 __host__ __device__ __forceinline__ int perm32(int rho) { const int n = rho >> 4, i = rho & 15; return 8 * (i >> 2) + 4 * n + (i & 3); }
-struct Unit { int pm, pn; };
-struct Gemm { const bf16_t* A; const bf16_t* Bt; int M, N, K; };
+struct Unit { int pm, pn, ks; };
+struct Gemm { const bf16_t* A; const bf16_t* Bt; int M, N, K, lda, ldb, S; };
 struct StaticOrder {
-  int nM, nN, nwg, G, c;
-  __device__ void init(int M, int N, int G_, int c_) { nM = M / BM; nN = N / BM; nwg = nM * nN; G = G_; c = c_; }
+  int nM, nN, nwg, per, G, c;
+  __device__ void init(int M, int N, int S, int G_, int c_) { nM = M / BM; nN = N / BM; per = nM * nN; nwg = per * S; G = G_; c = c_; }
   __device__ bool next(int i, Unit& u) const {
     const long L = (long)i * G + c; if (L >= nwg) return false;
-    int wgid = (int)L; { const int q = nwg / NXCD, r = nwg % NXCD, xcd = wgid % NXCD, off = wgid / NXCD; wgid = (xcd < r ? xcd * (q + 1) : r * (q + 1) + (xcd - r) * q) + off; }
+    u.ks = (int)(L / per);
+    int wgid = (int)(L % per); { const int q = per / NXCD, r = per % NXCD, xcd = wgid % NXCD, off = wgid / NXCD; wgid = (xcd < r ? xcd * (q + 1) : r * (q + 1) + (xcd - r) * q) + off; }
     const int nig = WGM * nN, gid = wgid / nig, fm = gid * WGM, gsz = (nM - fm) < WGM ? (nM - fm) : WGM;
     u.pm = fm + ((wgid % nig) % gsz); u.pn = (wgid % nig) / gsz; return true;
   }
@@ -149,10 +150,10 @@
   unsigned voffA[2], voffB[2];
 #pragma unroll
   for (int i = 0; i < 2; ++i) { int R, C; stage_rc(tid * 16 + i * 8192, R, C); const int Rb = Epi::PERM ? ((R & ~31) + perm32(R & 31)) : R;
-    voffA[i] = (unsigned)(R * K + C) * 2u; voffB[i] = (unsigned)(Rb * K + C) * 2u; }
+    voffA[i] = (unsigned)(R * g.lda + C) * 2u; voffB[i] = (unsigned)(Rb * g.ldb + C) * 2u; }
   const size_t kstep = (size_t)(BK * 2);
-  const size_t hstep = (size_t)HALF * K * 2;
-  const size_t tstep = 2 * hstep;
+  const size_t hstepA = (size_t)HALF * g.lda * 2, hstepB = (size_t)HALF * g.ldb * 2;
+  const size_t tstepA = 2 * hstepA, tstepB = 2 * hstepB, ksplit = (size_t)K * 2;
   const unsigned ldsw = (unsigned)wid * 1024u;
   const int aoff = lds_byte(wr * 64 + fr, fq * 8), boff = lds_byte(wc * 32 + fr, fq * 8);
 #define PG8_SA(b, h) (((b) * 2 + (h)) * HTB)
@@ -179,35 +180,35 @@
 #pragma unroll
         for (int n = 0; n < 2; ++n) acc[a][b][m][n] = (f32x4){0.f, 0.f, 0.f, 0.f};
   bf16x8 At[4][2], B0[2][2], B1[2][2];
-  const char* cA = (const char*)g.A + (size_t)cur.pm * tstep; const char* cB = (const char*)g.Bt + (size_t)cur.pn * tstep;
-  PG8_STAGE(PG8_SB(0, 0), cB, voffB); PG8_STAGE(PG8_SA(0, 0), cA, voffA); PG8_STAGE(PG8_SB(0, 1), cB + hstep, voffB); PG8_STAGE(PG8_SA(0, 1), cA + hstep, voffA);
+  const char* cA = (const char*)g.A + (size_t)cur.pm * tstepA + cur.ks * ksplit; const char* cB = (const char*)g.Bt + (size_t)cur.pn * tstepB + cur.ks * ksplit;
+  PG8_STAGE(PG8_SB(0, 0), cB, voffB); PG8_STAGE(PG8_SA(0, 0), cA, voffA); PG8_STAGE(PG8_SB(0, 1), cB + hstepB, voffB); PG8_STAGE(PG8_SA(0, 1), cA + hstepA, voffA);
   if (wr == 1) PG8_BAR;
   PG8_WAIT_V(4); PG8_BAR;
-  PG8_STAGE(PG8_SB(1, 0), cB + kstep, voffB); PG8_STAGE(PG8_SA(1, 0), cA + kstep, voffA); PG8_STAGE(PG8_SB(1, 1), cB + hstep + kstep, voffB);
+  PG8_STAGE(PG8_SB(1, 0), cB + kstep, voffB); PG8_STAGE(PG8_SA(1, 0), cA + kstep, voffA); PG8_STAGE(PG8_SB(1, 1), cB + hstepB + kstep, voffB);
   PG8_WAIT_V(6); PG8_BAR;
   for (;;) {
     const bool has_next = S.next(ui + 1, nxt);
-    const char* nA = has_next ? (const char*)g.A + (size_t)nxt.pm * tstep : cA; const char* nB = has_next ? (const char*)g.Bt + (size_t)nxt.pn * tstep : cB;
+    const char* nA = has_next ? (const char*)g.A + (size_t)nxt.pm * tstepA + nxt.ks * ksplit : cA; const char* nB = has_next ? (const char*)g.Bt + (size_t)nxt.pn * tstepB + nxt.ks * ksplit : cB;
     for (int t = 0; t < nt; t += 2) {
       const bool last = (t == nt - 2);
       const char* a1 = cA + (size_t)(t + 1) * kstep;
       const char* a2 = last ? nA : cA + (size_t)(t + 2) * kstep; const char* b2 = last ? nB : cB + (size_t)(t + 2) * kstep;
       const char* a3 = a2 + kstep; const char* b3 = b2 + kstep;
-      PG8_LDB(B0, 0, 0); PG8_SCHED; PG8_LDA(At, 0, 0); PG8_STAGE(PG8_SA(1, 1), a1 + hstep, voffA);
+      PG8_LDB(B0, 0, 0); PG8_SCHED; PG8_LDA(At, 0, 0); PG8_STAGE(PG8_SA(1, 1), a1 + hstepA, voffA);
       PG8_WAIT_L(8); PG8_BAR; PG8_WAIT_L(0); PG8_MMA(0, 0, At, B0); PG8_BAR; PG8_SCHED;
       PG8_LDB(B1, 0, 1); PG8_STAGE(PG8_SB(0, 0), b2, voffB);
       PG8_BAR; PG8_WAIT_L(0); PG8_MMA(0, 1, At, B1); PG8_BAR;
       PG8_LDA(At, 0, 1); PG8_STAGE(PG8_SA(0, 0), a2, voffA);
       PG8_BAR; PG8_WAIT_L(0); PG8_MMA(1, 0, At, B0); PG8_BAR; PG8_SCHED;
-      PG8_STAGE(PG8_SB(0, 1), b2 + hstep, voffB);
+      PG8_STAGE(PG8_SB(0, 1), b2 + hstepB, voffB);
       PG8_WAIT_V(6); PG8_BAR; PG8_MMA(1, 1, At, B1); PG8_BAR;
-      PG8_LDB(B0, 1, 0); PG8_SCHED; PG8_LDA(At, 1, 0); PG8_STAGE(PG8_SA(0, 1), a2 + hstep, voffA);
+      PG8_LDB(B0, 1, 0); PG8_SCHED; PG8_LDA(At, 1, 0); PG8_STAGE(PG8_SA(0, 1), a2 + hstepA, voffA);
       PG8_WAIT_L(8); PG8_BAR; PG8_WAIT_L(0); PG8_MMA(0, 0, At, B0); PG8_BAR; PG8_SCHED;
       PG8_LDB(B1, 1, 1); PG8_STAGE(PG8_SB(1, 0), b3, voffB);
       PG8_BAR; PG8_WAIT_L(0); PG8_MMA(0, 1, At, B1); PG8_BAR;
       PG8_LDA(At, 1, 1); PG8_STAGE(PG8_SA(1, 0), a3, voffA);
       PG8_BAR; PG8_WAIT_L(0); PG8_MMA(1, 0, At, B0); PG8_BAR; PG8_SCHED;
-      PG8_STAGE(PG8_SB(1, 1), b3 + hstep, voffB);
+      PG8_STAGE(PG8_SB(1, 1), b3 + hstepB, voffB);
       PG8_WAIT_V(6); PG8_BAR; PG8_MMA(1, 1, At, B1); PG8_BAR;
     }
     E(acc, cur, wr, wc, fr, fq);
@@ -301,6 +302,28 @@
       }
   }
 };
+struct EpiP {
+  static constexpr bool PERM = false;
+  float* Y; const float* gate;
+  __device__ __forceinline__ void operator()(const f32x4 (&acc)[2][2][4][2], const Unit& u, int wr, int wc, int fr, int fq) const {
+    const int row0 = u.pm * BM + wr * 64 + fr, col0 = u.pn * BM + wc * 32 + 4 * fq;
+    f32x4 gv[2][2];
+#pragma unroll
+    for (int bj = 0; bj < 2; ++bj)
+#pragma unroll
+      for (int n = 0; n < 2; ++n) gv[bj][n] = *(const f32x4*)(gate + col0 + bj * HALF + n * 16);
+#pragma unroll
+    for (int ai = 0; ai < 2; ++ai)
+#pragma unroll
+      for (int m = 0; m < 4; ++m) {
+        float* rowp = Y + ((size_t)u.ks * 1024 + row0 + ai * HALF + m * 16) * DM + col0;
+#pragma unroll
+        for (int bj = 0; bj < 2; ++bj)
+#pragma unroll
+          for (int n = 0; n < 2; ++n) *(f32x4*)(rowp + bj * HALF + n * 16) = gv[bj][n] * acc[ai][bj][m][n];
+      }
+  }
+};
 }
 
 __device__ __forceinline__ void phase_convert_weights(const KP& p, int layer, float* tile  ) {
@@ -349,13 +372,17 @@
 }
 
 __device__ __forceinline__ void phase_ln(const KP& p, const float* g, const float* bta, const float* mod_next, int sh_off, int nrows) {
+  const float* YC = (const float*)(p.ws + OFF_YC);
   const int tid_ = otid(), lane = tid_ & 63, wave = tid_ >> 6;
   bf16_t* HA = (bf16_t*)(p.ws + OFF_HA);
   for (int row = blockIdx.x * 8 + wave; row < nrows; row += gridDim.x * 8) {
     float* xr = xrow(p, row); const int b5 = row < NLAT ? row >> 12 : 4;
     f32x4 v[4]; float s = 0.f;
 #pragma unroll
-    for (int q = 0; q < 4; ++q) { v[q] = *(const f32x4*)(xr + q * 256 + lane * 4); s += v[q][0] + v[q][1] + v[q][2] + v[q][3]; }
+    for (int q = 0; q < 4; ++q) { v[q] = *(const f32x4*)(xr + q * 256 + lane * 4);
+      if (row >= NLAT) { const float* yp = YC + (size_t)(row - NLAT) * DM + q * 256 + lane * 4;
+        v[q] = v[q] * ALPHA + ((*(const f32x4*)yp + *(const f32x4*)(yp + 1024 * 1024)) + (*(const f32x4*)(yp + 2 * 1024 * 1024) + *(const f32x4*)(yp + 3 * 1024 * 1024))); }
+      s += v[q][0] + v[q][1] + v[q][2] + v[q][3]; }
     const float mu = allred64(s) * (1.0f / 1024.0f);
     float s2 = 0.f;
 #pragma unroll
@@ -477,23 +504,24 @@
   }
 }
 
-struct ScanRegs { u32x2 r[5]; unsigned short rv; unsigned short s0, s1; };
-
-__device__ __forceinline__ void scan_load(ScanRegs& R, int mixer, int chunk, int d, int b, int h, int rq, int cm, int lt, const KP& p) {
+constexpr int SBUF = 5696;
+struct ScanRegs { u32x2 r[5]; unsigned rv; unsigned short s0, s1; };
+
+__device__ __forceinline__ void scan_load(ScanRegs& R, int mixer, int chunk, int d, int b, int h, int rh, int cm, int lt, const KP& p) {
   if (chunk > NCHUNK - 1) chunk = NCHUNK - 1;
   const int st = lt >> 4, cq = lt & 15;
   const int row = seq_row(chunk * 16 + st, d, b, cm);
   const bf16_t* P = (const bf16_t*)(p.ws + OFF_P);
   if (mixer == 0) { const bf16_t* base = P + (size_t)row * LDP;
-    R.r[0] = *(const u32x2*)(base + 512 + d * 256 + h * 64 + cq * 4); R.r[1] = *(const u32x2*)(base + h * 64 + cq * 4); R.rv = base[256 + h * 64 + rq * 16 + cq]; }
+    R.r[0] = *(const u32x2*)(base + 512 + d * 256 + h * 64 + cq * 4); R.r[1] = *(const u32x2*)(base + h * 64 + cq * 4); R.rv = *(const unsigned*)(base + 256 + h * 64 + rh * 32 + cq * 2); }
   else if (mixer == 1) { const bf16_t* base = (const bf16_t*)(p.ws + OFF_RP) + (size_t)row * 2304 + h * 64 + cq * 4;
     R.r[0] = *(const u32x2*)(base + 1024 + d * 256); R.r[1] = *(const u32x2*)(base + 1536 + d * 256); R.r[2] = *(const u32x2*)(base + 256); R.r[3] = *(const u32x2*)(base + 768); R.r[4] = *(const u32x2*)(base);
-    R.rv = ((const bf16_t*)(p.ws + OFF_RP))[(size_t)row * 2304 + 512 + h * 64 + rq * 16 + cq]; }
+    R.rv = *(const unsigned*)((const bf16_t*)(p.ws + OFF_RP) + (size_t)row * 2304 + 512 + h * 64 + rh * 32 + cq * 2); }
   else if (mixer == 2) { const bf16_t* base = (const bf16_t*)(p.ws + OFF_GP) + (size_t)row * 768;
-    R.r[0] = *(const u32x2*)(base + 256 + h * 64 + cq * 4); R.r[1] = *(const u32x2*)(base + h * 64 + cq * 4); R.rv = base[512 + h * 64 + rq * 16 + cq];
+    R.r[0] = *(const u32x2*)(base + 256 + h * 64 + cq * 4); R.r[1] = *(const u32x2*)(base + h * 64 + cq * 4); R.rv = *(const unsigned*)(base + 512 + h * 64 + rh * 32 + cq * 2);
     if (cq == 0) { const float* gs = (const float*)(p.ws + OFF_GS) + (size_t)row * 16; R.r[2].x = __float_as_uint(gs[8 + d * 4 + h]); R.r[2].y = __float_as_uint(gs[d * 4 + h]); } }
   else { const bf16_t* base = P + (size_t)row * LDP + 3472;
-    R.r[0] = *(const u32x2*)(base + 256 + h * 64 + cq * 4); R.r[1] = *(const u32x2*)(base + h * 64 + cq * 4); R.rv = base[512 + h * 64 + rq * 16 + cq];
+    R.r[0] = *(const u32x2*)(base + 256 + h * 64 + cq * 4); R.r[1] = *(const u32x2*)(base + h * 64 + cq * 4); R.rv = *(const unsigned*)(base + 512 + h * 64 + rh * 32 + cq * 2);
     if (cq == 0) { R.s0 = base[768 + d * 4 + h]; R.s1 = base[776 + d * 4 + h]; } }
 }
 __device__ __forceinline__ void scan_stage(const ScanRegs& R, LAS float* buf, int mixer, int lt, const float (&ka)[4], float ib, float fb) {
@@ -502,7 +530,7 @@
   if (mixer == 0) { unpack4(R.r[0], a); unpack4(R.r[1], b);
     *(LAS f32x4*)(v0) = (f32x4){1.0f - a[0], 1.0f - a[1], 1.0f - a[2], 1.0f - a[3]}; *(LAS f32x4*)(v0 + 1024) = (f32x4){a[0], a[1], a[2], a[3]}; *(LAS f32x4*)(v0 + 2048) = (f32x4){b[0], b[1], b[2], b[3]}; }
   else if (mixer == 1) { float wl[4], aa[4], k[4], kk[4], r[4]; unpack4(R.r[0], wl); unpack4(R.r[1], aa); unpack4(R.r[2], k); unpack4(R.r[3], kk); unpack4(R.r[4], r);
-    #pragma unroll
+#pragma unroll
     for (int j = 0; j < 4; ++j) { wl[j] = __expf(-__expf(-softplusf_(-wl[j]) - 0.5f)); aa[j] = sigmoidf_(aa[j]); }
     *(LAS f32x4*)(v0) = (f32x4){wl[0], wl[1], wl[2], wl[3]};
     *(LAS f32x4*)(v0 + 1024) = (f32x4){kk[0] * aa[0], kk[1] * aa[1], kk[2] * aa[2], kk[3] * aa[3]};
@@ -510,101 +538,132 @@
     *(LAS f32x4*)(v0 + 3072) = (f32x4){kk[0], kk[1], kk[2], kk[3]}; *(LAS f32x4*)(v0 + 4096) = (f32x4){r[0], r[1], r[2], r[3]}; }
   else if (mixer == 2) { unpack4(R.r[0], a); unpack4(R.r[1], b);
     *(LAS f32x4*)(v0) = (f32x4){a[0], a[1], a[2], a[3]}; *(LAS f32x4*)(v0 + 1024) = (f32x4){b[0], b[1], b[2], b[3]};
-    if (cq == 0) { buf[5376 + st] = __uint_as_float(R.r[2].x); buf[5392 + st] = __uint_as_float(R.r[2].y); } }
+    if (cq == 0) { buf[5632 + st] = __uint_as_float(R.r[2].x); buf[5648 + st] = __uint_as_float(R.r[2].y); } }
   else { unpack4(R.r[0], a); unpack4(R.r[1], b);
     *(LAS f32x4*)(v0) = (f32x4){a[0] * 0.125f, a[1] * 0.125f, a[2] * 0.125f, a[3] * 0.125f}; *(LAS f32x4*)(v0 + 1024) = (f32x4){b[0], b[1], b[2], b[3]};
-    if (cq == 0) { buf[5376 + st] = sigmoidf_(bf2f(R.s1) + fb); buf[5392 + st] = __expf(bf2f(R.s0) + ib); } }
-  buf[5120 + lt] = bf2f(R.rv);
-}
-template <int NV> struct StepV { f32x4 v[NV]; float rv, s0, s1; };
-template <int NV, bool SC> __device__ __forceinline__ void ld_step(StepV<NV>& S, const LAS float* vb, const LAS float* buf, int t, int rw) {
+    if (cq == 0) { buf[5632 + st] = sigmoidf_(bf2f(R.s1) + fb); buf[5648 + st] = __expf(bf2f(R.s0) + ib); } }
+  buf[5120 + st * 32 + cq * 2] = bflo(R.rv); buf[5120 + st * 32 + cq * 2 + 1] = bfhi(R.rv);
+}
+template <int NV> struct StepV { f32x4 v[NV]; float rv[2], s0, s1; };
+template <int NV, bool SC> __device__ __forceinline__ void ld_step(StepV<NV>& S, const LAS float* vb, const LAS float* buf, int t, int r0) {
 #pragma unroll
   for (int i = 0; i < NV; ++i) S.v[i] = *(const LAS f32x4*)(vb + i * 1024 + t * 64);
-  S.rv = buf[5120 + t * 16 + rw];
-  if (SC) { S.s0 = buf[5376 + t]; S.s1 = buf[5392 + t]; } else { S.s0 = 0.f; S.s1 = 0.f; }
-}
-template <int MIX, int NV> __device__ __forceinline__ void scan_step(const StepV<NV>& c, float (&s)[4], float (&n)[4], float& myo, int kq, int t) {
-  float o;
-  if (MIX == 0) { const f32x4 f = c.v[0], k = c.v[1], q = c.v[2]; const float vj = c.rv; o = 0.f;
-#pragma unroll
-    for (int i = 0; i < 4; ++i) { s[i] = f[i] * s[i] + k[i] * vj; o += q[i] * s[i]; }
-    o = allred16(o);
-  } else if (MIX == 1) { const f32x4 w = c.v[0], kka = c.v[1], kd = c.v[2], kk = c.v[3], r = c.v[4]; const float vj = c.rv;
-    float sa = 0.f;
-#pragma unroll
-    for (int i = 0; i < 4; ++i) sa += s[i] * kk[i];
-    sa = allred16(sa); o = 0.f;
-#pragma unroll
-    for (int i = 0; i < 4; ++i) { s[i] = s[i] * w[i] + (vj * kd[i] - sa * kka[i]); o += s[i] * r[i]; }
-    o = allred16(o);
-  } else if (MIX == 2) { const f32x4 k = c.v[0], q = c.v[1]; const float vj = c.rv, a = c.s0, bt = c.s1;
-    float u = 0.f;
-#pragma unroll
-    for (int i = 0; i < 4; ++i) u += k[i] * s[i];
-    u = allred16(u) * a; const float cc = bt * (vj - u); o = 0.f;
-#pragma unroll
-    for (int i = 0; i < 4; ++i) { s[i] = a * s[i] + cc * k[i]; o += q[i] * s[i]; }
-    o = allred16(o);
-  } else { const f32x4 k = c.v[0], q = c.v[1]; const float vj = c.rv, f = c.s0, ig = c.s1;
-    const float iv = ig * vj; float num = 0.f, den = 0.f;
-#pragma unroll
-    for (int i = 0; i < 4; ++i) { s[i] = f * s[i] + iv * k[i]; n[i] = f * n[i] + ig * k[i]; num += q[i] * s[i]; den += q[i] * n[i]; }
-    num = allred16(num); den = allred16(den);
-    o = num / fmaxf(fabsf(den), 1.0f);
-  }
-  myo = (kq == t) ? o : myo;
-}
-template <int MIX, int NV, bool SC> __device__ __forceinline__ float scan_chunk(const LAS float* buf, int lt, float (&s)[4], float (&n)[4]) {
-  const int rw = lt >> 4, kq = lt & 15; float myo = 0.f;
+  S.rv[0] = buf[5120 + t * 32 + r0]; S.rv[1] = buf[5120 + t * 32 + r0 + 1];
+  if (SC) { S.s0 = buf[5632 + t]; S.s1 = buf[5648 + t]; } else { S.s0 = 0.f; S.s1 = 0.f; }
+}
+__device__ __forceinline__ float dot4(const f32x4 a, const float (&s)[4]) { return __builtin_fmaf(a[3], s[3], __builtin_fmaf(a[2], s[2], __builtin_fmaf(a[1], s[1], a[0] * s[0]))); }
+template <int MIX, int NV> __device__ __forceinline__ void scan_step(const StepV<NV>& c, float (&s)[2][4], float (&n)[2][4], float (&myo)[2], int kq, int t) {
+  float o[2];
+  if (MIX == 0) {
+#pragma unroll
+    for (int r = 0; r < 2; ++r) {
+#pragma unroll
+      for (int i = 0; i < 4; ++i) s[r][i] = __builtin_fmaf(c.v[0][i], s[r][i], c.v[1][i] * c.rv[r]);
+      o[r] = dot4(c.v[2], s[r]); }
+    o[0] = allred16(o[0]); o[1] = allred16(o[1]);
+  } else if (MIX == 1) {
+    float sa[2];
+#pragma unroll
+    for (int r = 0; r < 2; ++r) sa[r] = dot4(c.v[3], s[r]);
+    sa[0] = allred16(sa[0]); sa[1] = allred16(sa[1]);
+#pragma unroll
+    for (int r = 0; r < 2; ++r) {
+#pragma unroll
+      for (int i = 0; i < 4; ++i) s[r][i] = __builtin_fmaf(s[r][i], c.v[0][i], __builtin_fmaf(-sa[r], c.v[1][i], c.rv[r] * c.v[2][i]));
+      o[r] = dot4(c.v[4], s[r]); }
+    o[0] = allred16(o[0]); o[1] = allred16(o[1]);
+  } else if (MIX == 2) { const float a = c.s0, bt = c.s1;
+    float u[2];
+#pragma unroll
+    for (int r = 0; r < 2; ++r) u[r] = dot4(c.v[0], s[r]);
+    u[0] = allred16(u[0]); u[1] = allred16(u[1]);
+#pragma unroll
+    for (int r = 0; r < 2; ++r) { const float cc = bt * (c.rv[r] - u[r] * a);
+#pragma unroll
+      for (int i = 0; i < 4; ++i) s[r][i] = __builtin_fmaf(a, s[r][i], cc * c.v[0][i]);
+      o[r] = dot4(c.v[1], s[r]); }
+    o[0] = allred16(o[0]); o[1] = allred16(o[1]);
+  } else { const float f = c.s0, ig = c.s1;
+    float den[2];
+#pragma unroll
+    for (int r = 0; r < 2; ++r) { const float iv = ig * c.rv[r];
+#pragma unroll
+      for (int i = 0; i < 4; ++i) s[r][i] = __builtin_fmaf(f, s[r][i], iv * c.v[0][i]);
+      o[r] = dot4(c.v[1], s[r]); }
+#pragma unroll
+    for (int i = 0; i < 4; ++i) n[0][i] = __builtin_fmaf(f, n[0][i], ig * c.v[0][i]);
+    den[0] = allred16(dot4(c.v[1], n[0]));
+    o[0] = allred16(o[0]); o[1] = allred16(o[1]);
+    const float rd = __builtin_amdgcn_rcpf(fmaxf(fabsf(den[0]), 1.0f)); o[0] *= rd; o[1] *= rd;
+  }
+  myo[0] = (kq == t) ? o[0] : myo[0]; myo[1] = (kq == t) ? o[1] : myo[1];
+}
+template <int MIX, int NV, bool SC> __device__ __forceinline__ void scan_chunk(const LAS float* buf, int r0, int kq, float (&s)[2][4], float (&n)[2][4], float (&myo)[2]) {
   const LAS float* vb = buf + kq * 4;
-  StepV<NV> A, B; ld_step<NV, SC>(A, vb, buf, 0, rw);
+#define SCAN_PIN() asm volatile("" : "+v"(myo[0]), "+v"(myo[1]), "+v"(s[0][0]), "+v"(s[1][3]) :: "memory")
 #pragma unroll 1
-  for (int t = 0; t < 16; t += 2) {
-    ld_step<NV, SC>(B, vb, buf, t + 1, rw); scan_step<MIX, NV>(A, s, n, myo, kq, t);
-    ld_step<NV, SC>(A, vb, buf, t + 2, rw); scan_step<MIX, NV>(B, s, n, myo, kq, t + 1);
-  }
-  return myo;
-}
-__device__ __forceinline__ float scan_compute(const LAS float* buf, int mixer, int lt, float (&s)[4], float (&n)[4]) {
-  if (mixer == 0) return scan_chunk<0, 3, false>(buf, lt, s, n);
-  if (mixer == 1) return scan_chunk<1, 5, false>(buf, lt, s, n);
-  if (mixer == 2) return scan_chunk<2, 2, true>(buf, lt, s, n);
-  return scan_chunk<3, 2, true>(buf, lt, s, n);
-}
-
+  for (int t = 0; t < 16; t += 4) {
+    StepV<NV> A, B; ld_step<NV, SC>(A, vb, buf, t, r0); ld_step<NV, SC>(B, vb, buf, t + 1, r0);
+    scan_step<MIX, NV>(A, s, n, myo, kq, t); SCAN_PIN();
+    ld_step<NV, SC>(A, vb, buf, t + 2, r0);
+    scan_step<MIX, NV>(B, s, n, myo, kq, t + 1); SCAN_PIN();
+    ld_step<NV, SC>(B, vb, buf, t + 3, r0);
+    scan_step<MIX, NV>(A, s, n, myo, kq, t + 2);
+    scan_step<MIX, NV>(B, s, n, myo, kq, t + 3); SCAN_PIN();
+  }
+#undef SCAN_PIN
+}
+__device__ __forceinline__ void scan_compute(const LAS float* buf, int mixer, int r0, int kq, float (&s)[2][4], float (&n)[2][4], float (&myo)[2]) {
+  if (mixer == 0) scan_chunk<0, 3, false>(buf, r0, kq, s, n, myo);
+  else if (mixer == 1) scan_chunk<1, 5, false>(buf, r0, kq, s, n, myo);
+  else if (mixer == 2) scan_chunk<2, 2, true>(buf, r0, kq, s, n, myo);
+  else scan_chunk<3, 2, true>(buf, r0, kq, s, n, myo);
+}
+
+__device__ __forceinline__ void lds_barrier() { asm volatile("s_waitcnt lgkmcnt(0)\n\ts_barrier" ::: "memory"); }
 __device__ __forceinline__ void phase_scan(const KP& p, int layer, LAS float* lds) {
-  const int tid = otid(), half = tid >> 8, lt = tid & 255;
+  const int tid = otid(), role = __builtin_amdgcn_readfirstlane(tid >> 8), lt = tid & 255;
   const int odd = layer & 1;
-  LAS float* hb = lds + half * (2 * 5632);
+  LAS float* hb = lds;
   bf16_t* O = (bf16_t*)(p.ws + OFF_O);
-  for (int pair = blockIdx.x; pair < 256; pair += gridDim.x) {
-    const int item = half * 256 + pair, sub = item & 127;
-#ifdef FORCE_MIXER
-    const int mixer = FORCE_MIXER;
-#else
-    const int mixer = __builtin_amdgcn_readfirstlane(item >> 7);
-#endif
-    const int d = sub >> 6, b = (sub >> 4) & 3, h = (sub >> 2) & 3, rq = sub & 3;
+  for (int item = blockIdx.x; item < 256; item += gridDim.x) {
+    const int mixer = item >> 6, sub = item & 63;
+    const int d = sub >> 5, b = (sub >> 3) & 3, h = (sub >> 1) & 3, rh = sub & 1;
     const int cm = (mixer < 2) ? odd : !odd;
-    float ka[4] = {0.f, 0.f, 0.f, 0.f}, ib = 0.f, fb = 0.f;
-    if (mixer == 1) { const float* k_a = p.in[I_RKA] + layer * 256 + h * 64 + (lt & 15) * 4; ka[0] = k_a[0]; ka[1] = k_a[1]; ka[2] = k_a[2]; ka[3] = k_a[3]; }
-    if (mixer == 3) { ib = p.in[I_MIB][layer * 8 + d * 4 + h]; fb = p.in[I_MFB][layer * 8 + d * 4 + h]; }
-    float s[4] = {0.f, 0.f, 0.f, 0.f}, n[4] = {0.f, 0.f, 0.f, 0.f};
-    ScanRegs RA, RB;
-    scan_load(RA, mixer, 0, d, b, h, rq, cm, lt, p); scan_load(RB, mixer, 1, d, b, h, rq, cm, lt, p);
-    scan_stage(RA, hb, mixer, lt, ka, ib, fb);
-    scan_load(RA, mixer, 2, d, b, h, rq, cm, lt, p);
-    __syncthreads();
-    bf16_t* Od = O + (size_t)d * NTOK * 1024 + mixer * 256 + h * 64 + rq * 16 + (lt >> 4);
-    for (int c = 0; c < NCHUNK; c += 2) {
-      scan_stage(RB, hb + 5632, mixer, lt, ka, ib, fb);
-      scan_load(RB, mixer, c + 3, d, b, h, rq, cm, lt, p);
-      { const float o = scan_compute(hb, mixer, lt, s, n); Od[(size_t)seq_row(c * 16 + (lt & 15), d, b, cm) * 1024] = f2bf(o); }
-      __syncthreads();
+    if (role == 1) {
+      float ka[4] = {0.f, 0.f, 0.f, 0.f}, ib = 0.f, fb = 0.f;
+      if (mixer == 1) { const float* k_a = p.in[I_RKA] + layer * 256 + h * 64 + (lt & 15) * 4; ka[0] = k_a[0]; ka[1] = k_a[1]; ka[2] = k_a[2]; ka[3] = k_a[3]; }
+      if (mixer == 3) { ib = p.in[I_MIB][layer * 8 + d * 4 + h]; fb = p.in[I_MFB][layer * 8 + d * 4 + h]; }
+      ScanRegs RA, RB;
+      scan_load(RA, mixer, 0, d, b, h, rh, cm, lt, p); scan_load(RB, mixer, 1, d, b, h, rh, cm, lt, p);
       scan_stage(RA, hb, mixer, lt, ka, ib, fb);
-      scan_load(RA, mixer, c + 4, d, b, h, rq, cm, lt, p);
-      { const float o = scan_compute(hb + 5632, mixer, lt, s, n); Od[(size_t)seq_row((c + 1) * 16 + (lt & 15), d, b, cm) * 1024] = f2bf(o); }
-      __syncthreads();
+      scan_load(RA, mixer, 2, d, b, h, rh, cm, lt, p);
+      lds_barrier();
+      for (int c = 0; c < NCHUNK; c += 2) {
+        scan_stage(RB, hb + SBUF, mixer, lt, ka, ib, fb);
+        scan_load(RB, mixer, c + 3, d, b, h, rh, cm, lt, p);
+        lds_barrier();
+        scan_stage(RA, hb, mixer, lt, ka, ib, fb);
+        scan_load(RA, mixer, c + 4, d, b, h, rh, cm, lt, p);
+        lds_barrier();
+      }
+    } else {
+      const int kq = lt & 15, r0 = (lt >> 4) * 2;
+      float s[2][4], n[2][4];
+#pragma unroll
+      for (int r = 0; r < 2; ++r)
+#pragma unroll
+        for (int i = 0; i < 4; ++i) { s[r][i] = 0.f; n[r][i] = 0.f; }
+      bf16_t* Od = O + (size_t)d * NTOK * 1024 + mixer * 256 + h * 64 + rh * 32 + r0;
+      lds_barrier();
+      for (int c = 0; c < NCHUNK; c += 2) {
+        { float o[2] = {0.f, 0.f}; scan_compute(hb, mixer, r0, kq, s, n, o);
+          *(unsigned*)(Od + (size_t)seq_row(c * 16 + kq, d, b, cm) * 1024) = cvt_pk_bf16(o[0], o[1]); }
+        lds_barrier();
+        { float o[2] = {0.f, 0.f}; scan_compute(hb + SBUF, mixer, r0, kq, s, n, o);
+          *(unsigned*)(Od + (size_t)seq_row((c + 1) * 16 + kq, d, b, cm) * 1024) = cvt_pk_bf16(o[0], o[1]); }
+        lds_barrier();
+      }
     }
   }
 }
@@ -660,34 +719,42 @@
     const bool lastl = (layer == NLAYER - 1);
     const float* modl = MOD + (size_t)layer * 5 * 6144;
     pg8::StaticOrder S;
-    if (PH_MASK & 1) { pg8::Gemm g{(const bf16_t*)(p.ws + OFF_HA), (const bf16_t*)(p.ws + OFF_WIN), NTOK, LDP, 1024};
+    if (PH_MASK & 1) { pg8::Gemm g{(const bf16_t*)(p.ws + OFF_HA), (const bf16_t*)(p.ws + OFF_WIN), NTOK, LDP, 1024, 1024, 1024, 1};
       pg8::EpiB E{(bf16_t*)(p.ws + OFF_P), LDP, 0, (const float*)(p.ws + OFF_LB) + layer * 512, nullptr};
-      S.init(g.M, g.N, gridDim.x, blockIdx.x); pg8::gemm_phase(lds, g, S, E); }
+      S.init(g.M, g.N, g.S, gridDim.x, blockIdx.x); pg8::gemm_phase(lds, g, S, E); }
     xcd_barrier(xb);
     if (PH_MASK & 2) phase_prep(p, layer);
     xcd_barrier(xb);
-    if (PH_MASK & 4) { pg8::Gemm g{(const bf16_t*)(p.ws + OFF_U), (const bf16_t*)(p.ws + OFF_WC), NTOK, 1280, 384};
+    if (PH_MASK & 4) { pg8::Gemm g{(const bf16_t*)(p.ws + OFF_U), (const bf16_t*)(p.ws + OFF_WC), NTOK, 1280, 384, 384, 384, 1};
       pg8::EpiB E{(bf16_t*)(p.ws + OFF_RP), 2304, 2, p.in[I_RW0] + layer * 512, p.in[I_RA0] + layer * 512};
-      S.init(g.M, g.N, gridDim.x, blockIdx.x); pg8::gemm_phase(lds, g, S, E); }
+      S.init(g.M, g.N, g.S, gridDim.x, blockIdx.x); pg8::gemm_phase(lds, g, S, E); }
     xcd_barrier(xb);
     if (PH_MASK & 8) phase_scan(p, layer, (LAS float*)lds);
     xcd_barrier(xb);
     const int nrows = lastl ? NLAT : NTOK;
     if (PH_MASK & 16) phase_finish(p, layer, nrows);
     xcd_barrier(xb);
-    if (PH_MASK & 32) { pg8::Gemm g{(const bf16_t*)(p.ws + OFF_YMIX), (const bf16_t*)(p.ws + OFF_WOUT), nrows, 1024, 1024};
+    { pg8::Gemm g{(const bf16_t*)(p.ws + OFF_YMIX), (const bf16_t*)(p.ws + OFF_WOUT), NLAT, 1024, 1024, 1024, 1024, 1};
       pg8::EpiR E{p.out, (float*)(p.ws + OFF_XC), modl + 2 * 1024};
-      S.init(g.M, g.N, gridDim.x, blockIdx.x); pg8::gemm_phase(lds, g, S, E); }
+      S.init(g.M, g.N, g.S, gridDim.x, blockIdx.x); pg8::gemm_phase(lds, g, S, E); }
+    if (!lastl) {
+      pg8::Gemm g{(const bf16_t*)(p.ws + OFF_YMIX) + (size_t)NLAT * 1024, (const bf16_t*)(p.ws + OFF_WOUT), 1024, 1024, 256, 1024, 1024, 4};
+      pg8::EpiP E{(float*)(p.ws + OFF_YC), modl + 4 * 6144 + 2 * 1024};
+      S.init(g.M, g.N, g.S, gridDim.x, (blockIdx.x + 128) & 255); pg8::gemm_phase(lds, g, S, E); }
     xcd_barrier(xb);
     phase_ln(p, p.in[I_LN1G] + layer * 1024, p.in[I_LN1B] + layer * 1024, modl, 3 * 1024, nrows);
     xcd_barrier(xb);
-    if (PH_MASK & 64) { pg8::Gemm g{(const bf16_t*)(p.ws + OFF_HA), (const bf16_t*)(p.ws + OFF_W1), nrows, DFF, 1024};
+    if (PH_MASK & 64) { pg8::Gemm g{(const bf16_t*)(p.ws + OFF_HA), (const bf16_t*)(p.ws + OFF_W1), nrows, DFF, 1024, 1024, 1024, 1};
       pg8::EpiB E{(bf16_t*)(p.ws + OFF_HID), DFF, 1, nullptr, nullptr};
-      S.init(g.M, g.N, gridDim.x, blockIdx.x); pg8::gemm_phase(lds, g, S, E); }
-    xcd_barrier(xb);
-    if (PH_MASK & 128) { pg8::Gemm g{(const bf16_t*)(p.ws + OFF_HID), (const bf16_t*)(p.ws + OFF_W2), nrows, 1024, DFF};
+      S.init(g.M, g.N, g.S, gridDim.x, blockIdx.x); pg8::gemm_phase(lds, g, S, E); }
+    xcd_barrier(xb);
+    { pg8::Gemm g{(const bf16_t*)(p.ws + OFF_HID), (const bf16_t*)(p.ws + OFF_W2), NLAT, 1024, DFF, DFF, DFF, 1};
       pg8::EpiR E{p.out, (float*)(p.ws + OFF_XC), modl + 5 * 1024};
-      S.init(g.M, g.N, gridDim.x, blockIdx.x); pg8::gemm_phase(lds, g, S, E); }
+      S.init(g.M, g.N, g.S, gridDim.x, blockIdx.x); pg8::gemm_phase(lds, g, S, E); }
+    if (!lastl) {
+      pg8::Gemm g{(const bf16_t*)(p.ws + OFF_HID) + (size_t)NLAT * DFF, (const bf16_t*)(p.ws + OFF_W2), 1024, 1024, 1024, DFF, DFF, 4};
+      pg8::EpiP E{(float*)(p.ws + OFF_YC), modl + 4 * 6144 + 5 * 1024};
+      S.init(g.M, g.N, g.S, gridDim.x, (blockIdx.x + 128) & 255); pg8::gemm_phase(lds, g, S, E); }
     xcd_barrier(xb);
     phase_ln(p, p.in[I_LN2G] + layer * 1024, p.in[I_LN2B] + layer * 1024, lastl ? nullptr : modl + 5 * 6144, 0, nrows);
     if (!lastl) { __syncthreads(); phase_convert_weights(p, layer + 1, ldsf); xcd_barrier(xb); }
```

Result: faster. 6.863 ms (-16.7%).
